# Optimization experiments

Measured on AMD Instinct MI355X. Metric: run time of the kernel, lower is better.

## Reference

```python
"""One inference step of a hybrid diffusion / flow-matching backbone (DEPTH layers, shared weights).

Each layer: adaLN modulation (shift/scale/gate from SiLU(cond) @ w_mod), sandwich RMSNorm, a
parallel-branch token mixer (A: GQA with per-head q/k RMSNorm and 2-D axial rotary; B: bidirectional
multi-scale retention, chunkwise-recurrent; C: multi-head latent attention with low-rank KV and a
decoupled 2-D rotary key) fed by ONE combined input projection, branch outputs projected to D_MODEL,
merged by per-channel sigmoid gates, then one output projection; then a squared-ReLU MLP.
Context tokens are an un-noised prefix through the same weights: modulated by c_ctx, they read only
context; latent tokens read latent + all context keys in one softmax, and retention scans over latent
start from the final context states of the same direction.

Inputs:
  x_prompt (BATCH, SEQ, D_MODEL)             context tokens of new requests (group i)
  x_sample (DEC_BATCH, DEC_SEQ, D_MODEL)     noisy latent tokens, 64-wide grid (group ii)
  c        (DEC_BATCH, D_MODEL)              conditioning vectors of group ii
  cache_attn_k / cache_attn_v (DEC_BATCH, DEPTH, PAST_LEN, A_KV_HEADS, HEAD_DIM)
  state_ret_fwd / state_ret_bwd (DEC_BATCH, DEPTH, B_HEADS, B_QK_DIM, B_V_DIM)
  cache_mla_ckv   (DEC_BATCH, DEPTH, PAST_LEN, C_KV_RANK)
  cache_mla_krope (DEC_BATCH, DEPTH, PAST_LEN, C_ROPE_DIM)
  c_ctx (D_MODEL,) learned context modulation vector; then per-layer weights stacked on a DEPTH axis.
Output tuple:
  (y_prompt (BATCH, SEQ, D_MODEL), y_sample (DEC_BATCH, DEC_SEQ, D_MODEL),
   new_attn_k (BATCH, DEPTH, SEQ, A_KV_HEADS, HEAD_DIM), new_attn_v (same),
   new_ret_fwd (BATCH, DEPTH, B_HEADS, B_QK_DIM, B_V_DIM), new_ret_bwd (same),
   new_mla_ckv (BATCH, DEPTH, SEQ, C_KV_RANK), new_mla_krope (BATCH, DEPTH, SEQ, C_ROPE_DIM))
"""
import jax, jax.numpy as jnp
from jax import lax

D_MODEL = 2048
BATCH = 16
SEQ = 256
DEPTH = 4
DEC_BATCH = 2
DEC_SEQ = 4096
PAST_LEN = 512

GRID_W = 64
HEAD_DIM = 128
ROPE_THETA = 10000.0
EPS = 1e-6
Q_BLOCK = 128
A_HEADS = 8
A_KV_HEADS = 2
B_HEADS = 4
B_QK_DIM = 128
B_V_DIM = 256
B_CHUNK = 128
C_HEADS = 8
C_Q_RANK = 512
C_KV_RANK = 256
C_NOPE_DIM = 128
C_ROPE_DIM = 64
C_V_DIM = 128
D_FF = 4 * D_MODEL
N_BRANCH = 3
A_Q_W = A_HEADS * HEAD_DIM
A_KV_W = A_KV_HEADS * HEAD_DIM
B_QK_W = B_HEADS * B_QK_DIM
B_V_W = B_HEADS * B_V_DIM
GATE_W = N_BRANCH * D_MODEL
IN_WIDTH = A_Q_W + 2 * A_KV_W + 2 * B_QK_W + 2 * B_V_W + C_Q_RANK + C_KV_RANK + C_ROPE_DIM + GATE_W


def rms_norm(x, g):
    xf = x.astype(jnp.float32)
    y = xf * lax.rsqrt(jnp.mean(xf * xf, axis=-1, keepdims=True) + EPS)
    return (y * g.astype(jnp.float32)).astype(x.dtype)


def grid_positions(n_tokens):
    rows = n_tokens // GRID_W
    row = jnp.repeat(jnp.arange(rows, dtype=jnp.int32), GRID_W)
    col = jnp.tile(jnp.arange(GRID_W, dtype=jnp.int32), rows)
    return row, col


def rope_1d(x, pos):
    half = x.shape[-1] // 2
    inv = ROPE_THETA ** (-jnp.arange(half, dtype=jnp.float32) / half)
    ang = pos.astype(jnp.float32)[:, None] * inv[None, :]
    cos = jnp.cos(ang)[None, :, None, :]
    sin = jnp.sin(ang)[None, :, None, :]
    x1 = x[..., :half].astype(jnp.float32)
    x2 = x[..., half:].astype(jnp.float32)
    return jnp.concatenate([x1 * cos - x2 * sin, x2 * cos + x1 * sin], axis=-1).astype(x.dtype)


def rope_2d(x, row, col):
    h = x.shape[-1] // 2
    return jnp.concatenate([rope_1d(x[..., :h], row), rope_1d(x[..., h:], col)], axis=-1)


def block_attention(q, k, v, scale):
    b, nq, hq, dq = q.shape
    g = k.shape[2]
    rep = hq // g
    nblk = nq // Q_BLOCK
    qb = q.reshape(b, nblk, Q_BLOCK, g, rep, dq).transpose(1, 0, 2, 3, 4, 5)

    def one_block(qblk):
        s = jnp.einsum('bqgrd,bkgd->bgrqk', qblk, k, preferred_element_type=jnp.float32) * scale
        p = jax.nn.softmax(s, axis=-1).astype(v.dtype)
        return jnp.einsum('bgrqk,bkge->bqgre', p, v)

    o = lax.map(one_block, qb)
    return o.transpose(1, 0, 2, 3, 4, 5).reshape(b, nq, hq, v.shape[-1])


def retention_scan(q, k, v, log_gamma, s0):
    b, n, h, dk = q.shape
    dv = v.shape[-1]
    nc = n // B_CHUNK
    qc = q.reshape(b, nc, B_CHUNK, h, dk).astype(jnp.float32)
    kc = k.reshape(b, nc, B_CHUNK, h, dk).astype(jnp.float32) * (dk ** -0.5)
    vc = v.reshape(b, nc, B_CHUNK, h, dv).astype(jnp.float32)
    lg = log_gamma.astype(jnp.float32)
    idx = jnp.arange(B_CHUNK, dtype=jnp.float32)
    diff = idx[:, None] - idx[None, :]
    decay_in = jnp.where(diff[None] >= 0, jnp.exp(jnp.maximum(diff, 0.0)[None] * lg[:, None, None]), 0.0)
    q_decay = jnp.exp((idx + 1.0)[None, :] * lg[:, None])
    k_decay = jnp.exp((B_CHUNK - 1.0 - idx)[None, :] * lg[:, None])
    chunk_decay = jnp.exp(B_CHUNK * lg)
    scores = jnp.einsum('bnihd,bnjhd->bnhij', qc, kc) * decay_in
    o_inner = jnp.einsum('bnhij,bnjhe->bnihe', scores, vc)
    kv = jnp.einsum('bnjhd,hj,bnjhe->bnhde', kc, k_decay, vc)

    def step(s, kv_n):
        return chunk_decay[None, :, None, None] * s + kv_n, s

    s_final, s_prev = lax.scan(step, s0.astype(jnp.float32), jnp.moveaxis(kv, 1, 0))
    s_prev = jnp.moveaxis(s_prev, 0, 1)
    o_cross = jnp.einsum('bnihd,bnhde->bnihe', qc, s_prev) * q_decay.T[None, None, :, :, None]
    o = (o_inner + o_cross).reshape(b, n, h, dv).astype(v.dtype)
    return o, s_final


def bidir_retention(q, k, v, lg_f, lg_b, s0_f, s0_b):
    o_f, s_f = retention_scan(q, k, v, lg_f, s0_f)
    o_b, s_b = retention_scan(q[:, ::-1], k[:, ::-1], v[:, ::-1], lg_b, s0_b)
    return o_f + o_b[:, ::-1], s_f, s_b


def mixer(h, p, pos, ctx):
    b, n, _ = h.shape
    widths = [A_Q_W, A_KV_W, A_KV_W, B_QK_W, B_QK_W, B_V_W, B_V_W, C_Q_RANK, C_KV_RANK, C_ROPE_DIM]
    offsets = []
    acc = 0
    for w in widths:
        acc += w
        offsets.append(acc)
    proj = h @ p['w_in']
    a_q, a_k, a_v, b_q, b_k, b_v, b_g, c_ql, c_kvl, c_kr, gates = jnp.split(proj, offsets, axis=-1)

    a_q = rms_norm(a_q.reshape(b, n, A_HEADS, HEAD_DIM), p['attn_q_norm'])
    a_k = rms_norm(a_k.reshape(b, n, A_KV_HEADS, HEAD_DIM), p['attn_k_norm'])
    a_v = a_v.reshape(b, n, A_KV_HEADS, HEAD_DIM)
    b_q = b_q.reshape(b, n, B_HEADS, B_QK_DIM)
    b_k = b_k.reshape(b, n, B_HEADS, B_QK_DIM)
    b_v = b_v.reshape(b, n, B_HEADS, B_V_DIM)
    lg_f = jax.nn.log_sigmoid(p['ret_decay_fwd'].astype(jnp.float32))
    lg_b = jax.nn.log_sigmoid(p['ret_decay_bwd'].astype(jnp.float32))
    cq = rms_norm(c_ql, p['mla_q_norm']) @ p['w_mla_uq']
    cq = cq.reshape(b, n, C_HEADS, C_NOPE_DIM + C_ROPE_DIM)
    q_nope, q_rope = cq[..., :C_NOPE_DIM], cq[..., C_NOPE_DIM:]
    ckv = rms_norm(c_kvl, p['mla_kv_norm'])
    krope = c_kr

    if pos is None:
        keys_a, vals_a = a_k, a_v
        s0_f = jnp.zeros((b, B_HEADS, B_QK_DIM, B_V_DIM), jnp.float32)
        s0_b = s0_f
        ckv_all, krope_all = ckv, krope
    else:
        row, col = pos
        ctx_k, ctx_v, s0_f, s0_b, ctx_ckv, ctx_krope = ctx
        a_q = rope_2d(a_q, row, col)
        keys_a = jnp.concatenate([rope_2d(a_k, row, col), ctx_k.astype(a_k.dtype)], axis=1)
        vals_a = jnp.concatenate([a_v, ctx_v.astype(a_v.dtype)], axis=1)
        b_q = rope_2d(b_q, row, col)
        b_k = rope_2d(b_k, row, col)
        q_rope = rope_2d(q_rope, row, col)
        krope_lat = rope_2d(krope[:, :, None, :], row, col)[:, :, 0, :]
        ckv_all = jnp.concatenate([ckv, ctx_ckv.astype(ckv.dtype)], axis=1)
        krope_all = jnp.concatenate([krope_lat, ctx_krope.astype(krope.dtype)], axis=1)

    o_a = block_attention(a_q, keys_a, vals_a, HEAD_DIM ** -0.5).reshape(b, n, A_Q_W)

    o_b, s_f, s_b = bidir_retention(b_q, b_k, b_v, lg_f, lg_b, s0_f, s0_b)
    o_b = rms_norm(o_b, p['ret_gn'].reshape(B_HEADS, B_V_DIM)).reshape(b, n, B_V_W)
    o_b = jax.nn.silu(b_g) * o_b

    nk = ckv_all.shape[1]
    kv_up = (ckv_all @ p['w_mla_ukv']).reshape(b, nk, C_HEADS, C_NOPE_DIM + C_V_DIM)
    k_nope, v_c = kv_up[..., :C_NOPE_DIM], kv_up[..., C_NOPE_DIM:]
    k_c = jnp.concatenate([k_nope, jnp.broadcast_to(krope_all[:, :, None, :], (b, nk, C_HEADS, C_ROPE_DIM))], axis=-1)
    q_c = jnp.concatenate([q_nope, q_rope], axis=-1)
    o_c = block_attention(q_c, k_c, v_c, (C_NOPE_DIM + C_ROPE_DIM) ** -0.5).reshape(b, n, C_HEADS * C_V_DIM)

    g = jax.nn.sigmoid(gates.reshape(b, n, N_BRANCH, D_MODEL))
    merged = (g[:, :, 0] * (o_a @ p['w_branch_a'])
              + g[:, :, 1] * (o_b @ p['w_branch_b'])
              + g[:, :, 2] * (o_c @ p['w_branch_c']))
    out = merged @ p['w_out']
    if pos is None:
        return out, (a_k, a_v, s_f, s_b, ckv, krope)
    return out, None


def layer(x, mod, p, pos, ctx):
    shift1, scale1, gate1, shift2, scale2, gate2 = jnp.split(mod[:, None, :].astype(x.dtype), 6, axis=-1)
    h = rms_norm(x, p['g_pre_mix']) * (1.0 + scale1) + shift1
    m, new_ctx = mixer(h, p, pos, ctx)
    x = x + gate1 * rms_norm(m, p['g_post_mix'])
    h = rms_norm(x, p['g_pre_mlp']) * (1.0 + scale2) + shift2
    f = jnp.square(jax.nn.relu(h @ p['w_mlp_up'])) @ p['w_mlp_down']
    x = x + gate2 * rms_norm(f, p['g_post_mlp'])
    return x, new_ctx


def _normal(k, shape, scale):
    return jax.random.normal(k, shape, jnp.float32) * scale


def setup_inputs(seed: int = 0) -> dict:
    key = jax.random.key(seed)
    ks = jax.random.split(key, 40)
    D = D_MODEL
    base_decay = jnp.log(2.0 ** (5.0 + jnp.arange(B_HEADS, dtype=jnp.float32)) - 1.0)
    return {
        'x_prompt': _normal(ks[0], (BATCH, SEQ, D), 1.0),
        'x_sample': _normal(ks[1], (DEC_BATCH, DEC_SEQ, D), 1.0),
        'c': _normal(ks[2], (DEC_BATCH, D), 1.0),
        'cache_attn_k': _normal(ks[3], (DEC_BATCH, DEPTH, PAST_LEN, A_KV_HEADS, HEAD_DIM), 1.0),
        'cache_attn_v': _normal(ks[4], (DEC_BATCH, DEPTH, PAST_LEN, A_KV_HEADS, HEAD_DIM), 1.0),
        'state_ret_fwd': _normal(ks[5], (DEC_BATCH, DEPTH, B_HEADS, B_QK_DIM, B_V_DIM), 0.3),
        'state_ret_bwd': _normal(ks[6], (DEC_BATCH, DEPTH, B_HEADS, B_QK_DIM, B_V_DIM), 0.3),
        'cache_mla_ckv': _normal(ks[7], (DEC_BATCH, DEPTH, PAST_LEN, C_KV_RANK), 1.0),
        'cache_mla_krope': _normal(ks[8], (DEC_BATCH, DEPTH, PAST_LEN, C_ROPE_DIM), 1.0),
        'c_ctx': _normal(ks[9], (D,), 1.0),
        'w_mod': _normal(ks[10], (DEPTH, D, 6 * D), 0.5 * D ** -0.5),
        'b_mod': _normal(ks[11], (DEPTH, 6 * D), 0.02),
        'g_pre_mix': 1.0 + _normal(ks[12], (DEPTH, D), 0.02),
        'g_post_mix': 1.0 + _normal(ks[13], (DEPTH, D), 0.02),
        'g_pre_mlp': 1.0 + _normal(ks[14], (DEPTH, D), 0.02),
        'g_post_mlp': 1.0 + _normal(ks[15], (DEPTH, D), 0.02),
        'w_in': _normal(ks[16], (DEPTH, D, IN_WIDTH), D ** -0.5),
        'attn_q_norm': 1.0 + _normal(ks[17], (DEPTH, HEAD_DIM), 0.02),
        'attn_k_norm': 1.0 + _normal(ks[18], (DEPTH, HEAD_DIM), 0.02),
        'ret_decay_fwd': base_decay[None, :] + _normal(ks[19], (DEPTH, B_HEADS), 0.1),
        'ret_decay_bwd': base_decay[None, :] + _normal(ks[20], (DEPTH, B_HEADS), 0.1),
        'ret_gn': 1.0 + _normal(ks[21], (DEPTH, B_V_W), 0.02),
        'mla_q_norm': 1.0 + _normal(ks[22], (DEPTH, C_Q_RANK), 0.02),
        'mla_kv_norm': 1.0 + _normal(ks[23], (DEPTH, C_KV_RANK), 0.02),
        'w_mla_uq': _normal(ks[24], (DEPTH, C_Q_RANK, C_HEADS * (C_NOPE_DIM + C_ROPE_DIM)), C_Q_RANK ** -0.5),
        'w_mla_ukv': _normal(ks[25], (DEPTH, C_KV_RANK, C_HEADS * (C_NOPE_DIM + C_V_DIM)), C_KV_RANK ** -0.5),
        'w_branch_a': _normal(ks[26], (DEPTH, A_Q_W, D), A_Q_W ** -0.5),
        'w_branch_b': _normal(ks[27], (DEPTH, B_V_W, D), B_V_W ** -0.5),
        'w_branch_c': _normal(ks[28], (DEPTH, C_HEADS * C_V_DIM, D), (C_HEADS * C_V_DIM) ** -0.5),
        'w_out': _normal(ks[29], (DEPTH, D, D), D ** -0.5),
        'w_mlp_up': _normal(ks[30], (DEPTH, D, D_FF), D ** -0.5),
        'w_mlp_down': _normal(ks[31], (DEPTH, D_FF, D), D_FF ** -0.5),
    }


def reference(x_prompt, x_sample, c, cache_attn_k, cache_attn_v, state_ret_fwd, state_ret_bwd,
              cache_mla_ckv, cache_mla_krope, c_ctx, w_mod, b_mod, g_pre_mix, g_post_mix,
              g_pre_mlp, g_post_mlp, w_in, attn_q_norm, attn_k_norm, ret_decay_fwd, ret_decay_bwd,
              ret_gn, mla_q_norm, mla_kv_norm, w_mla_uq, w_mla_ukv, w_branch_a, w_branch_b,
              w_branch_c, w_out, w_mlp_up, w_mlp_down):
    row, col = grid_positions(x_sample.shape[1])
    y_p = x_prompt
    y_s = x_sample
    ak_l, av_l, sf_l, sb_l, ckv_l, kr_l = [], [], [], [], [], []
    for l in range(DEPTH):
        p = {
            'g_pre_mix': g_pre_mix[l], 'g_post_mix': g_post_mix[l],
            'g_pre_mlp': g_pre_mlp[l], 'g_post_mlp': g_post_mlp[l],
            'w_in': w_in[l], 'attn_q_norm': attn_q_norm[l], 'attn_k_norm': attn_k_norm[l],
            'ret_decay_fwd': ret_decay_fwd[l], 'ret_decay_bwd': ret_decay_bwd[l], 'ret_gn': ret_gn[l],
            'mla_q_norm': mla_q_norm[l], 'mla_kv_norm': mla_kv_norm[l],
            'w_mla_uq': w_mla_uq[l], 'w_mla_ukv': w_mla_ukv[l],
            'w_branch_a': w_branch_a[l], 'w_branch_b': w_branch_b[l], 'w_branch_c': w_branch_c[l],
            'w_out': w_out[l], 'w_mlp_up': w_mlp_up[l], 'w_mlp_down': w_mlp_down[l],
        }
        mod_ctx = (jax.nn.silu(c_ctx) @ w_mod[l] + b_mod[l])[None, :]
        y_p, (ak, av, sf, sb, ckv, kr) = layer(y_p, mod_ctx, p, None, None)
        ak_l.append(ak); av_l.append(av); sf_l.append(sf); sb_l.append(sb); ckv_l.append(ckv); kr_l.append(kr)
        mod_lat = jax.nn.silu(c) @ w_mod[l] + b_mod[l]
        ctx = (cache_attn_k[:, l], cache_attn_v[:, l], state_ret_fwd[:, l], state_ret_bwd[:, l],
               cache_mla_ckv[:, l], cache_mla_krope[:, l])
        y_s, _ = layer(y_s, mod_lat, p, (row, col), ctx)
    new_attn_k = jnp.stack(ak_l, axis=1)
    new_attn_v = jnp.stack(av_l, axis=1)
    new_ret_fwd = jnp.stack(sf_l, axis=1)
    new_ret_bwd = jnp.stack(sb_l, axis=1)
    new_mla_ckv = jnp.stack(ckv_l, axis=1)
    new_mla_krope = jnp.stack(kr_l, axis=1)
    return (y_p, y_s, new_attn_k, new_attn_v, new_ret_fwd, new_ret_bwd, new_mla_ckv, new_mla_krope)
```

## Files before the change

kernel.hip:

```cpp
#include <hip/hip_runtime.h>
#include <cstdio>
#include <cstdint>

#define LAS __attribute__((address_space(3)))
#define GAS __attribute__((address_space(1)))
typedef unsigned short bf16_t;
typedef short bf16x8 __attribute__((ext_vector_type(8)));
typedef short s16x4 __attribute__((ext_vector_type(4)));
typedef float f32x4 __attribute__((ext_vector_type(4)));
typedef float f32x2 __attribute__((ext_vector_type(2)));
typedef float f32x16 __attribute__((ext_vector_type(16)));
typedef unsigned u32x4 __attribute__((ext_vector_type(4)));
typedef unsigned u32x2 __attribute__((ext_vector_type(2)));

constexpr int DM = 2048, NCTX = 4096, NLAT = 8192, NTOK = 12288, DEPTH = 4, DFF = 8192;
constexpr int NPROJ = 11776;
constexpr int C_AQ = 0, C_AK = 1024, C_AV = 1280, C_BQ = 1536, C_BK = 2048, C_BV = 2560, C_BG = 3584, C_CQL = 4608, C_CKV = 5120, C_CKR = 5376, C_GATE = 5632;
constexpr int NALL = 13312;
constexpr int KVL = 4608;
constexpr float EPS = 1e-6f;
constexpr int NWAVES = 8, NTHR = 512;

constexpr size_t WS_CTL = 0, CTL_BYTES = 1u << 20;
constexpr size_t WS_MOD = CTL_BYTES;
constexpr size_t WS_WIN = 2u << 20;
constexpr size_t SZ_WIN = (size_t)NPROJ * DM * 2;
constexpr size_t WS_WUQ = WS_WIN + 4 * SZ_WIN;
constexpr size_t SZ_WUQ = (size_t)1536 * 512 * 2;
constexpr size_t WS_WUKV = WS_WUQ + 4 * SZ_WUQ;
constexpr size_t SZ_WUKV = (size_t)2048 * 256 * 2;
constexpr size_t WS_WBR = WS_WUKV + 4 * SZ_WUKV;
constexpr size_t SZ_WBR1 = (size_t)2048 * 1024 * 2;
constexpr size_t WS_WOUT = WS_WBR + 12 * SZ_WBR1;
constexpr size_t SZ_WOUT = (size_t)2048 * 2048 * 2;
constexpr size_t WS_WUP = WS_WOUT + 4 * SZ_WOUT;
constexpr size_t SZ_WUP = (size_t)8192 * 2048 * 2;
constexpr size_t WS_WDN = WS_WUP + 4 * SZ_WUP;
constexpr size_t WS_H = WS_WDN + 4 * SZ_WUP;
constexpr size_t WS_PROJ = WS_H + (size_t)NTOK * DM * 2;
constexpr size_t WS_KA = WS_PROJ + (size_t)NTOK * NPROJ * 2;
constexpr size_t WS_VA = WS_KA + (size_t)NALL * 256 * 2;
constexpr size_t WS_CKV = WS_VA + (size_t)NALL * 256 * 2;
constexpr size_t WS_KROPE = WS_CKV + (size_t)NALL * 256 * 2;
constexpr size_t WS_CQ = WS_KROPE + (size_t)NALL * 64 * 2;
constexpr size_t WS_KVUP = WS_CQ + (size_t)NTOK * 1536 * 2;
constexpr size_t WS_OABC = WS_KVUP + (size_t)NALL * 2048 * 2;
constexpr size_t SZ_O1 = (size_t)NTOK * 1024 * 2;
constexpr size_t WS_MERGED = WS_OABC + 3 * SZ_O1;
constexpr size_t WS_PART = WS_MERGED + (size_t)NTOK * DM * 2;
constexpr size_t SZ_PART1 = (size_t)NTOK * DM * 4;
constexpr size_t WS_END = WS_PART + 2 * SZ_PART1;
constexpr size_t RET_ST = 32768;
constexpr size_t WS_RKV = WS_PART;
constexpr size_t WS_RS = WS_PART + (size_t)96 * 4 * 2 * RET_ST * 4;
static_assert(WS_RS + (size_t)96 * 4 * 2 * RET_ST * 2 <= WS_END, "ws map");

constexpr int LDS_BYTES = 147456;
constexpr int LDSCTL_OFF = 131072;
constexpr int LDS_RS_OFF = 131072 + 1024;

__device__ __forceinline__ unsigned cvt_pk_bf16(float lo, float hi) { unsigned r; asm volatile("v_cvt_pk_bf16_f32 %0, %1, %2" : "=v"(r) : "v"(lo), "v"(hi)); return r; }
__device__ __forceinline__ float bf_lo(unsigned u) { return __uint_as_float(u << 16); }
__device__ __forceinline__ float bf_hi(unsigned u) { return __uint_as_float(u & 0xffff0000u); }
template <int X> __device__ __forceinline__ float swz_xor(float v) { return __int_as_float(__builtin_amdgcn_ds_swizzle(__float_as_int(v), 0x1f | (X << 10))); }
__device__ __forceinline__ float wave_sum(float v) {
    v += swz_xor<1>(v); v += swz_xor<2>(v); v += swz_xor<4>(v); v += swz_xor<8>(v); v += swz_xor<16>(v);
    auto rr = __builtin_amdgcn_permlane32_swap(__float_as_uint(v), __float_as_uint(v), false, false);
    return __uint_as_float(rr[0]) + __uint_as_float(rr[1]);
}
__device__ __forceinline__ float fast_exp(float x) { return __builtin_amdgcn_exp2f(x * 1.4426950408889634f); }
__device__ __forceinline__ float sigmoidf_(float x) { return __builtin_amdgcn_rcpf(1.0f + fast_exp(-x)); }
__device__ __forceinline__ float siluf_(float x) { return x * sigmoidf_(x); }
#define LDS_WAIT() asm volatile("s_waitcnt lgkmcnt(0)" ::: "memory")
#define VM_WAIT() asm volatile("s_waitcnt vmcnt(0)" ::: "memory")

#define XB_TMO      128
#define XB_XCNT(j)  (256  + 64 * (j))
#define XB_XSUB(j)  (1280 + 64 * (j))
#define XB_XGEN(j)  (2304 + 64 * (j))
#define XB_TOP      3328
#define XB_TOPGEN   3392
#define XCD_BAR_WORDS 3456
#define XB_SPIN_CAP (1u << 22)
__device__ __forceinline__ unsigned xb_ld(unsigned* p)              { return __hip_atomic_load(p, __ATOMIC_RELAXED, __HIP_MEMORY_SCOPE_AGENT); }
__device__ __forceinline__ unsigned xb_add(unsigned* p, unsigned v) { return __hip_atomic_fetch_add(p, v, __ATOMIC_RELAXED, __HIP_MEMORY_SCOPE_AGENT); }
__device__ __forceinline__ unsigned xb_xcc_id() { return (unsigned)__builtin_amdgcn_s_getreg((3 << 11) | 20) & 0xFu; }
#define XB_SPIN(cond, bar) do { unsigned _sp = 0; while (cond) { __builtin_amdgcn_s_sleep(1); \
    if ((++_sp & 255u) == 0u) { if (xb_ld(&(bar)[XB_TMO])) break; if (_sp > XB_SPIN_CAP) { atomicAdd(&(bar)[XB_TMO], 1u); break; } } } } while (0)
struct XcdBarrier { unsigned* bar; unsigned x; volatile LAS unsigned* st; };
__device__ __forceinline__ XcdBarrier xcd_barrier_post(unsigned* bar, volatile LAS unsigned* st) {
    XcdBarrier b; b.bar = bar; b.x = xb_xcc_id(); b.st = st;
    if (threadIdx.x == 0) (void)xb_add(&bar[XB_XCNT(b.x)], 1u);
    return b;
}
__device__ __forceinline__ void xcd_barrier_complete(unsigned* bar, unsigned x, unsigned& nloc, unsigned& nx) {
    const unsigned G = gridDim.x * gridDim.y * gridDim.z;
    unsigned sum, cnt, mine, sp = 0u;
    for (;;) {
        sum = 0u; cnt = 0u; mine = 0u;
#pragma unroll
        for (unsigned j = 0; j < 16; ++j) { const unsigned c = xb_ld(&bar[XB_XCNT(j)]); sum += c; cnt += (c > 0u) ? 1u : 0u; mine = (j == x) ? c : mine; }
        if (sum == G) break;
        __builtin_amdgcn_s_sleep(1);
        if ((++sp & 255u) == 0u) { if (xb_ld(&bar[XB_TMO])) break; if (sp > XB_SPIN_CAP) { atomicAdd(&bar[XB_TMO], 1u); break; } }
    }
    nloc = mine > 0u ? mine : 1u; nx = cnt > 0u ? cnt : 1u;
}
__device__ __forceinline__ void xcd_barrier(const XcdBarrier& b, const bool leader) {
    asm volatile("s_waitcnt vmcnt(0)" ::: "memory");
    __syncthreads();
    if (leader) {
        unsigned* bar = b.bar;
        __builtin_amdgcn_s_waitcnt(0);
        unsigned nloc = b.st[0], nx = b.st[1];
        if (nloc == 0u) { xcd_barrier_complete(bar, b.x, nloc, nx); b.st[0] = nloc; b.st[1] = nx; }
        const unsigned old = xb_add(&bar[XB_XSUB(b.x)], 1u);
        const unsigned gen = old / nloc;
        if (old + 1u == (gen + 1u) * nloc) {
            __builtin_amdgcn_fence(__ATOMIC_RELEASE, "agent");
            asm volatile("s_waitcnt vmcnt(0)" ::: "memory");
            const unsigned og = xb_add(&bar[XB_TOP], 1u);
            const unsigned tg = og / nx;
            if (og + 1u == (tg + 1u) * nx) xb_add(&bar[XB_TOPGEN], 1u);
            else XB_SPIN(xb_ld(&bar[XB_TOPGEN]) == tg, bar);
            __builtin_amdgcn_fence(__ATOMIC_ACQUIRE, "agent");
            xb_add(&bar[XB_XGEN(b.x)], 1u);
            asm volatile("s_waitcnt vmcnt(0)" ::: "memory");
        } else {
            XB_SPIN(xb_ld(&bar[XB_XGEN(b.x)]) == gen, bar);
            __builtin_amdgcn_fence(__ATOMIC_ACQUIRE, "agent");
            asm volatile("s_waitcnt vmcnt(0)" ::: "memory");
        }
    }
    __syncthreads();
}

namespace pg8 {
constexpr int BM = 256, BK = 64, HALF = 128, HTB = HALF * BK * 2, STAGE_BYTES = 8 * HTB, NXCD = 8, WGM = 8;
__host__ __device__ __forceinline__ int lds_byte(int r, int c) { const int st = (r >> 4) * 2 + (c >> 5), rr = r & 15, cc = c & 31, ob = rr * 64 + cc * 2; return st * 1024 + (ob ^ (((ob >> 9) & 1) << 5)); }
__host__ __device__ __forceinline__ void stage_rc(int b, int& R, int& C) { const int st = b / 1024, sb = b % 1024, swz = sb ^ (((sb >> 9) & 1) << 5); R = (st >> 1) * 16 + swz / 64; C = (st & 1) * 32 + (swz % 64) / 2; }
__host__ __device__ __forceinline__ int perm32(int rho) { const int n = rho >> 4, i = rho & 15; return 8 * (i >> 2) + 4 * n + (i & 3); }

struct Unit { int pm, pn, z; };
template <int M, int N, int NZ, bool ZINNER>
__device__ __forceinline__ bool next_unit(int k, int G, int c, Unit& u) {
    constexpr int nM = M / BM, nN = N / BM, nNx = ZINNER ? nN : nN * NZ, nwg = nM * nNx;
    int i, z;
    if (ZINNER) { i = k / NZ; z = k - i * NZ; } else { i = k; z = 0; }
    const int L = i * G + c; if (L >= nwg) return false;
    int wgid = L; { constexpr int q = nwg / NXCD, r = nwg % NXCD; const int xcd = wgid % NXCD, off = wgid / NXCD; wgid = (xcd < r ? xcd * (q + 1) : r * (q + 1) + (xcd - r) * q) + off; }
    constexpr int nig = WGM * nNx; const int gid = wgid / nig, fm = gid * WGM, gsz = (nM - fm) < WGM ? (nM - fm) : WGM;
    u.pm = fm + ((wgid % nig) % gsz); const int pnx = (wgid % nig) / gsz;
    if (ZINNER) { u.pn = pnx; u.z = z; } else { u.z = pnx / nN; u.pn = pnx - u.z * nN; }
    return true;
}

template <int ACT  > struct EpiBf16 {
    static constexpr bool PERM = true;
    bf16_t* O; int ldc;
    __device__ __forceinline__ void operator()(const f32x4 (&acc)[2][2][4][2], const Unit& u, int wr, int wc, int fr, int fq) const {
        const int row0 = u.pm * BM + wr * 64 + fr; const int col0 = u.pn * BM + wc * 32 + 8 * fq;
#pragma unroll
        for (int ai = 0; ai < 2; ++ai)
#pragma unroll
            for (int m = 0; m < 4; ++m) { bf16_t* rowp = O + (size_t)(row0 + ai * HALF + m * 16) * ldc + col0;
#pragma unroll
                for (int bj = 0; bj < 2; ++bj) { f32x4 v0 = acc[ai][bj][m][0], v1 = acc[ai][bj][m][1];
                    if (ACT == 1) {
#pragma unroll
                        for (int j = 0; j < 4; ++j) { const float a = fmaxf(v0[j], 0.f), b = fmaxf(v1[j], 0.f); v0[j] = a * a; v1[j] = b * b; } }
                    u32x4 w; w.x = cvt_pk_bf16(v0[0], v0[1]); w.y = cvt_pk_bf16(v0[2], v0[3]); w.z = cvt_pk_bf16(v1[0], v1[1]); w.w = cvt_pk_bf16(v1[2], v1[3]);
                    *(u32x4*)(rowp + bj * HALF) = w; } }
    }
};
struct EpiF32Z {
    static constexpr bool PERM = false;
    float* C; int ldc; size_t zstride;
    __device__ __forceinline__ void operator()(const f32x4 (&acc)[2][2][4][2], const Unit& u, int wr, int wc, int fr, int fq) const {
        const int row0 = u.pm * BM + wr * 64 + fr, col0 = u.pn * BM + wc * 32 + 4 * fq; float* Cz = C + (size_t)u.z * zstride;
#pragma unroll
        for (int ai = 0; ai < 2; ++ai)
#pragma unroll
            for (int m = 0; m < 4; ++m) { float* rowp = Cz + (size_t)(row0 + ai * HALF + m * 16) * ldc + col0;
#pragma unroll
                for (int bj = 0; bj < 2; ++bj)
#pragma unroll
                    for (int n = 0; n < 2; ++n) *(f32x4*)(rowp + bj * HALF + n * 16) = acc[ai][bj][m][n]; }
    }
};
struct EpiBranch {
    static constexpr bool PERM = true;
    const bf16_t* gates; int ldg;
    float* scr; bf16_t* O;
    __device__ __forceinline__ void operator()(const f32x4 (&acc)[2][2][4][2], const Unit& u, int wr, int wc, int fr, int fq) const {
        const int row0 = u.pm * BM + wr * 64 + fr; const int col0 = u.pn * BM + wc * 32 + 8 * fq;
#pragma unroll
        for (int ai = 0; ai < 2; ++ai)
#pragma unroll
            for (int m = 0; m < 4; ++m) { const size_t row = (size_t)(row0 + ai * HALF + m * 16);
#pragma unroll
                for (int bj = 0; bj < 2; ++bj) { const int col = col0 + bj * HALF;
                    const u32x4 g = *(const u32x4*)(gates + row * ldg + (size_t)u.z * 2048 + col);
                    f32x4 v0 = acc[ai][bj][m][0], v1 = acc[ai][bj][m][1];
                    v0[0] *= sigmoidf_(bf_lo(g.x)); v0[1] *= sigmoidf_(bf_hi(g.x)); v0[2] *= sigmoidf_(bf_lo(g.y)); v0[3] *= sigmoidf_(bf_hi(g.y));
                    v1[0] *= sigmoidf_(bf_lo(g.z)); v1[1] *= sigmoidf_(bf_hi(g.z)); v1[2] *= sigmoidf_(bf_lo(g.w)); v1[3] *= sigmoidf_(bf_hi(g.w));
                    float* sp = scr + row * 2048 + col;
                    if (u.z != 0) { v0 += *(const f32x4*)sp; v1 += *(const f32x4*)(sp + 4); }
                    if (u.z != 2) { *(f32x4*)sp = v0; *(f32x4*)(sp + 4) = v1; }
                    else { u32x4 w; w.x = cvt_pk_bf16(v0[0], v0[1]); w.y = cvt_pk_bf16(v0[2], v0[3]); w.z = cvt_pk_bf16(v1[0], v1[1]); w.w = cvt_pk_bf16(v1[2], v1[3]);
                        *(u32x4*)(O + row * 2048 + col) = w; } } }
    }
};

template <class Epi, int M, int N, int LDA, int LDB, int KU, int NZ, bool ZINNER, size_t AZS, size_t BZS, bool ALIGN_EPI = true>
__device__ __forceinline__ void gemm_phase(LAS unsigned char* lds, const int tid, const void* Aptr, const void* Bptr, int G, int c, const Epi& E) {
    const char* const Abase = (const char*)Aptr; const char* const Bbase = (const char*)Bptr;
    const int wid = __builtin_amdgcn_readfirstlane(tid >> 6), lane = tid & 63, wr = wid >> 2, wc = wid & 3, fr = lane & 15, fq = lane >> 4;
    constexpr int nt = KU / BK;
    unsigned voffA[2], voffB[2];
#pragma unroll
    for (int i = 0; i < 2; ++i) { int R, C; stage_rc(tid * 16 + i * 8192, R, C); const int Rb = Epi::PERM ? ((R & ~31) + perm32(R & 31)) : R;
        voffA[i] = (unsigned)(R * LDA + C) * 2u; voffB[i] = (unsigned)(Rb * LDB + C) * 2u; }
    constexpr size_t kstep = (size_t)(BK * 2);
    constexpr size_t hstepA = (size_t)HALF * LDA * 2, hstepB = (size_t)HALF * LDB * 2;
    constexpr size_t tstepA = 2 * hstepA, tstepB = 2 * hstepB;
    const unsigned ldsw = (unsigned)wid * 1024u;
    const int aoff = lds_byte(wr * 64 + fr, fq * 8), boff = lds_byte(wc * 32 + fr, fq * 8);
#define PG8_SA(b, h) (((b) * 2 + (h)) * HTB)
#define PG8_SB(b, h) ((4 + (b) * 2 + (h)) * HTB)
#define PG8_STAGE(bufoff, gbase, voff) do { _Pragma("unroll") for (int _i = 0; _i < 2; ++_i) \
        __builtin_amdgcn_global_load_lds((const unsigned*)((const char*)(gbase) + (voff)[_i]), (LAS unsigned*)(lds + (bufoff) + ldsw + _i * 8192), 16, 0, 0); } while (0)
#define PG8_LDA(dst, b, h) do { _Pragma("unroll") for (int m = 0; m < 4; ++m) _Pragma("unroll") for (int k = 0; k < 2; ++k) dst[m][k] = *(const LAS bf16x8*)(lds + PG8_SA(b, h) + aoff + m * 2048 + k * 1024); } while (0)
#define PG8_LDB(dst, b, h) do { _Pragma("unroll") for (int n = 0; n < 2; ++n) _Pragma("unroll") for (int k = 0; k < 2; ++k) dst[n][k] = *(const LAS bf16x8*)(lds + PG8_SB(b, h) + boff + n * 2048 + k * 1024); } while (0)
#define PG8_MMA(ai, bj, At, Bt) do { __builtin_amdgcn_s_setprio(1); _Pragma("unroll") for (int m = 0; m < 4; ++m) _Pragma("unroll") for (int n = 0; n < 2; ++n) _Pragma("unroll") for (int k = 0; k < 2; ++k) \
        acc[ai][bj][m][n] = __builtin_amdgcn_mfma_f32_16x16x32_bf16(Bt[n][k], At[m][k], acc[ai][bj][m][n], 0, 0, 0); __builtin_amdgcn_s_setprio(0); } while (0)
#define PG8_WAIT_V(n) asm volatile("s_waitcnt vmcnt(" #n ")" ::: "memory")
#define PG8_WAIT_L(n) asm volatile("s_waitcnt lgkmcnt(" #n ")" ::: "memory")
#define PG8_BAR __builtin_amdgcn_s_barrier()
#define PG8_SCHED __builtin_amdgcn_sched_barrier(0)
    Unit cur, nxt; int ui = 0;
    if (!next_unit<M, N, NZ, ZINNER>(0, G, c, cur)) return;
    f32x4 acc[2][2][4][2];
#pragma unroll
    for (int a = 0; a < 2; ++a)
#pragma unroll
        for (int b = 0; b < 2; ++b)
#pragma unroll
            for (int m = 0; m < 4; ++m)
#pragma unroll
                for (int n = 0; n < 2; ++n) acc[a][b][m][n] = (f32x4){0.f, 0.f, 0.f, 0.f};
    bf16x8 At[4][2], B0[2][2], B1[2][2];
    const char* cA = Abase + (size_t)cur.z * AZS + (size_t)cur.pm * tstepA; const char* cB = Bbase + (size_t)cur.z * BZS + (size_t)cur.pn * tstepB;
    PG8_STAGE(PG8_SB(0, 0), cB, voffB); PG8_STAGE(PG8_SB(0, 1), cB + hstepB, voffB); PG8_STAGE(PG8_SA(0, 0), cA, voffA); PG8_STAGE(PG8_SA(0, 1), cA + hstepA, voffA);
    if (wr == 1) PG8_BAR;
    PG8_WAIT_V(2); PG8_BAR;
    PG8_STAGE(PG8_SB(1, 0), cB + kstep, voffB); PG8_STAGE(PG8_SA(1, 0), cA + kstep, voffA); PG8_STAGE(PG8_SB(1, 1), cB + hstepB + kstep, voffB);
    PG8_WAIT_V(6); PG8_BAR;
    for (;;) {
        const bool has_next = next_unit<M, N, NZ, ZINNER>(ui + 1, G, c, nxt);
        const char* nA = has_next ? Abase + (size_t)nxt.z * AZS + (size_t)nxt.pm * tstepA : cA; const char* nB = has_next ? Bbase + (size_t)nxt.z * BZS + (size_t)nxt.pn * tstepB : cB;
#pragma nounroll
        for (int t = 0; t < nt; t += 2) {
            const bool last = (t == nt - 2);
            const char* a1 = cA + (size_t)(t + 1) * kstep;
            const char* a2 = last ? nA : cA + (size_t)(t + 2) * kstep; const char* b2 = last ? nB : cB + (size_t)(t + 2) * kstep;
            const char* a3 = a2 + kstep; const char* b3 = b2 + kstep;
            PG8_LDB(B0, 0, 0); PG8_LDB(B1, 0, 1); PG8_SCHED; PG8_LDA(At, 0, 0); PG8_STAGE(PG8_SA(1, 1), a1 + hstepA, voffA);
            PG8_WAIT_V(8); PG8_WAIT_L(0); PG8_BAR; PG8_MMA(0, 0, At, B0); PG8_MMA(0, 1, At, B1); PG8_BAR; PG8_SCHED;
            PG8_LDA(At, 0, 1); PG8_STAGE(PG8_SB(0, 0), b2, voffB); PG8_STAGE(PG8_SB(0, 1), b2 + hstepB, voffB); PG8_STAGE(PG8_SA(0, 0), a2, voffA);
            PG8_WAIT_V(8); PG8_WAIT_L(0); PG8_BAR; PG8_MMA(1, 0, At, B0); PG8_MMA(1, 1, At, B1); PG8_BAR; PG8_SCHED;
            PG8_LDB(B0, 1, 0); PG8_LDB(B1, 1, 1); PG8_SCHED; PG8_LDA(At, 1, 0); PG8_STAGE(PG8_SA(0, 1), a2 + hstepA, voffA);
            PG8_WAIT_V(8); PG8_WAIT_L(0); PG8_BAR; PG8_MMA(0, 0, At, B0); PG8_MMA(0, 1, At, B1); PG8_BAR; PG8_SCHED;
            PG8_LDA(At, 1, 1); PG8_STAGE(PG8_SB(1, 0), b3, voffB); PG8_STAGE(PG8_SB(1, 1), b3 + hstepB, voffB); PG8_STAGE(PG8_SA(1, 0), a3, voffA);
            PG8_WAIT_V(8); PG8_WAIT_L(0); PG8_BAR; PG8_MMA(1, 0, At, B0); PG8_MMA(1, 1, At, B1); PG8_BAR; PG8_SCHED;
        }
        if constexpr (ALIGN_EPI) { if (wr == 0) PG8_BAR; }
        E(acc, cur, wr, wc, fr, fq);
        if (!has_next) break;
#pragma unroll
        for (int a = 0; a < 2; ++a)
#pragma unroll
            for (int b = 0; b < 2; ++b)
#pragma unroll
                for (int m = 0; m < 4; ++m)
#pragma unroll
                    for (int n = 0; n < 2; ++n) acc[a][b][m][n] = (f32x4){0.f, 0.f, 0.f, 0.f};
        cur = nxt; cA = nA; cB = nB; ++ui;
        if constexpr (ALIGN_EPI) { if (wr == 1) PG8_BAR; }
    }
    PG8_WAIT_V(0);
    if constexpr (!ALIGN_EPI) { if (wr == 0) PG8_BAR; }
    PG8_BAR;
#undef PG8_SA
#undef PG8_SB
#undef PG8_STAGE
#undef PG8_LDA
#undef PG8_LDB
#undef PG8_MMA
#undef PG8_WAIT_V
#undef PG8_WAIT_L
#undef PG8_BAR
#undef PG8_SCHED
}
}

namespace att {
constexpr int NW = 8, QBLK = 32, KVBLK = 64;
constexpr int SHM_T = KVBLK * 128 * 2;
#define KSWZ(row, colB) ((row) * 256 + ((colB) ^ (((row) & 7) << 4)))
#define SBAR() __builtin_amdgcn_sched_barrier(0)
__device__ __forceinline__ int crow(int r, int hi) { return (r & 3) + 8 * (r >> 2) + 4 * hi; }
__device__ __forceinline__ int v_st(int k, int c) { const int kk = (k & ~0xC) | ((k & 4) << 1) | ((k & 8) >> 1); return ((kk >> 3) * 4 + (c >> 5)) * 512 + ((kk & 7) * 32 + (c & 31)) * 2; }
__device__ __forceinline__ int v_rd_base(int lane) { return ((lane & 3) << 3) | (((lane >> 2) & 3) << 6) | (((lane >> 4) & 1) << 5) | (((lane >> 5) & 1) << 8); }
constexpr int v_rd_off(int d0, int ks, int half) { return d0 * 512 + ks * 4096 + half * 2048; }
template <int OFF> __device__ __forceinline__ s16x4 tr_read(int vb) {
    s16x4 r; asm volatile("ds_read_b64_tr_b16 %0, %1 offset:%2" : "=&v"(r) : "v"(vb), "i"(OFF) : "memory"); return r;
}
#define PKLH(L, H) (bf16x8){L[0], L[1], L[2], L[3], H[0], H[1], H[2], H[3]}
template <int D0> __device__ __forceinline__ void pv_one(f32x16& od, int vb, bf16x8 pa0, bf16x8 pa1, bf16x8 pa2, bf16x8 pa3) {
    const s16x4 l0 = tr_read<v_rd_off(D0, 0, 0)>(vb), h0 = tr_read<v_rd_off(D0, 0, 1)>(vb), l1 = tr_read<v_rd_off(D0, 1, 0)>(vb), h1 = tr_read<v_rd_off(D0, 1, 1)>(vb);
    const s16x4 l2 = tr_read<v_rd_off(D0, 2, 0)>(vb), h2 = tr_read<v_rd_off(D0, 2, 1)>(vb), l3 = tr_read<v_rd_off(D0, 3, 0)>(vb), h3 = tr_read<v_rd_off(D0, 3, 1)>(vb);
    asm volatile("s_waitcnt lgkmcnt(0)" ::: "memory"); SBAR();
    od = __builtin_amdgcn_mfma_f32_32x32x16_bf16(pa0, PKLH(l0, h0), od, 0, 0, 0);
    od = __builtin_amdgcn_mfma_f32_32x32x16_bf16(pa1, PKLH(l1, h1), od, 0, 0, 0);
    od = __builtin_amdgcn_mfma_f32_32x32x16_bf16(pa2, PKLH(l2, h2), od, 0, 0, 0);
    od = __builtin_amdgcn_mfma_f32_32x32x16_bf16(pa3, PKLH(l3, h3), od, 0, 0, 0);
}
__device__ __forceinline__ void pv_d0(f32x16* o, int vb, bf16x8 pa0, bf16x8 pa1, bf16x8 pa2, bf16x8 pa3) {
    pv_one<0>(o[0], vb, pa0, pa1, pa2, pa3); pv_one<1>(o[1], vb, pa0, pa1, pa2, pa3); pv_one<2>(o[2], vb, pa0, pa1, pa2, pa3); pv_one<3>(o[3], vb, pa0, pa1, pa2, pa3);
}
__device__ __forceinline__ void p_to_frags(const f32x16& p0, const f32x16& p1, bf16x8& pa0, bf16x8& pa1, bf16x8& pa2, bf16x8& pa3) {
#define PK4(P, BASE, OUT) do { unsigned a0 = cvt_pk_bf16(P[BASE + 0], P[BASE + 1]), a1 = cvt_pk_bf16(P[BASE + 2], P[BASE + 3]);   \
    unsigned b0 = cvt_pk_bf16(P[BASE + 4], P[BASE + 5]), b1 = cvt_pk_bf16(P[BASE + 6], P[BASE + 7]);                              \
    auto r0 = __builtin_amdgcn_permlane32_swap(a0, b0, false, false); auto r1 = __builtin_amdgcn_permlane32_swap(a1, b1, false, false); \
    u32x4 w = {r0[0], r1[0], r0[1], r1[1]}; OUT = *reinterpret_cast<bf16x8*>(&w); } while (0)
    PK4(p0, 0, pa0); PK4(p0, 8, pa1); PK4(p1, 0, pa2); PK4(p1, 8, pa3);
#undef PK4
}
template <int DQK> struct Cfg { static constexpr float SCALE = DQK == 128 ? 0.088388347648318440f : 0.072168783648703220f; static constexpr float THR = 8.f; };
template <int DQK>
__device__ __forceinline__ void partialSM(f32x16& p0, f32x16& p1, float& m_reg, float& mn, float& alpha) {
    constexpr float SCALE = Cfg<DQK>::SCALE, THR = Cfg<DQK>::THR;
    constexpr float C = SCALE * 1.4426950408889634f;
    float pmax = p0[0];
#pragma unroll
    for (int r = 1; r < 16; ++r) pmax = fmaxf(pmax, p0[r]);
#pragma unroll
    for (int r = 0; r < 16; ++r) pmax = fmaxf(pmax, p1[r]);
    { auto rr = __builtin_amdgcn_permlane32_swap(__float_as_uint(pmax), __float_as_uint(pmax), false, false);
      pmax = fmaxf(__uint_as_float(rr[0]), __uint_as_float(rr[1])); }
    if (__builtin_expect(__all(pmax - m_reg <= THR / SCALE), 1)) { mn = m_reg; alpha = 1.f; }
    else { mn = fmaxf(m_reg, pmax); alpha = __builtin_amdgcn_exp2f((m_reg - mn) * C); m_reg = mn; }
    float mnC = -mn * C;
#pragma unroll
    for (int r = 0; r < 16; ++r) p0[r] = fmaf(p0[r], C, mnC);
#pragma unroll
    for (int r = 0; r < 16; ++r) p1[r] = fmaf(p1[r], C, mnC);
#pragma unroll
    for (int r = 0; r < 16; ++r) p0[r] = __builtin_amdgcn_exp2f(p0[r]);
}
__device__ __forceinline__ void finishSM(f32x16& p0, f32x16& p1, float alpha, float& l_reg, bf16x8& pa0, bf16x8& pa1, bf16x8& pa2, bf16x8& pa3) {
#pragma unroll
    for (int r = 0; r < 16; ++r) p1[r] = __builtin_amdgcn_exp2f(p1[r]);
    float ps = 0;
#pragma unroll
    for (int r = 0; r < 16; ++r) ps += p0[r];
#pragma unroll
    for (int r = 0; r < 16; ++r) ps += p1[r];
    { auto rr = __builtin_amdgcn_permlane32_swap(__float_as_uint(ps), __float_as_uint(ps), false, false);
      ps = __uint_as_float(rr[0]) + __uint_as_float(rr[1]); }
    l_reg = l_reg * alpha + ps;
    p_to_frags(p0, p1, pa0, pa1, pa2, pa3);
}
template <int DQK>
__device__ __forceinline__ void qkt(f32x16& p0, f32x16& p1, const LAS char* Ks, const LAS char* Rs, const bf16x8* qr, int r32, int hi) {
    p0 = f32x16{}; p1 = f32x16{};
#pragma unroll
    for (int d0 = 0; d0 < 8; ++d0) { const int cb = (d0 * 16 + hi * 8) * 2;
        const bf16x8 b0 = *reinterpret_cast<const LAS bf16x8*>(Ks + KSWZ(r32, cb));
        const bf16x8 b1 = *reinterpret_cast<const LAS bf16x8*>(Ks + KSWZ(32 + r32, cb));
        p0 = __builtin_amdgcn_mfma_f32_32x32x16_bf16(b0, qr[d0], p0, 0, 0, 0);
        p1 = __builtin_amdgcn_mfma_f32_32x32x16_bf16(b1, qr[d0], p1, 0, 0, 0); }
    if constexpr (DQK == 192) {
#pragma unroll
        for (int d0 = 0; d0 < 4; ++d0) { const int cb = (d0 * 16 + hi * 8) * 2;
            const bf16x8 b0 = *reinterpret_cast<const LAS bf16x8*>(Rs + KSWZ(r32, cb));
            const bf16x8 b1 = *reinterpret_cast<const LAS bf16x8*>(Rs + KSWZ(32 + r32, cb));
            p0 = __builtin_amdgcn_mfma_f32_32x32x16_bf16(b0, qr[8 + d0], p0, 0, 0, 0);
            p1 = __builtin_amdgcn_mfma_f32_32x32x16_bf16(b1, qr[8 + d0], p1, 0, 0, 0); }
    }
}
template <int DQK> constexpr int attn_lds_bytes() { return 4 * SHM_T + (DQK == 192 ? 2 * SHM_T : 0) + NW * 64 * 4; }

template <int DQK, int LDQ, int LDK, int LDV, int LDO>
__device__ __forceinline__ void attn_body(const bf16_t* __restrict__ Qb, const bf16_t* __restrict__ Kh, const bf16_t* __restrict__ Rh, const bf16_t* __restrict__ Vh,
                                          bf16_t* __restrict__ Ob, int seq, LAS char* lds, const int tid) {
    constexpr int ND = DQK / 16;
    const int wid = tid >> 6, lane = tid & 63, r32 = lane & 31, hi = lane >> 5;
    LAS char* V_lds = lds; LAS char* K_lds = lds + 2 * SHM_T; LAS char* R_lds = lds + 4 * SHM_T;
    LAS float* wsl = (LAS float*)(lds + 4 * SHM_T + (DQK == 192 ? 2 * SHM_T : 0)) + wid * 64; LAS float* li_l = wsl; LAS float* al_l = wsl + 32;
    float m_reg = -1e30f, l_reg = 0; f32x16 o[4] = {}; bf16x8 qr[ND];
    const bf16_t* Qw = Qb + (long)(wid * QBLK + r32) * LDQ + hi * 8;
#pragma unroll
    for (int d0 = 0; d0 < ND; ++d0) qr[d0] = *reinterpret_cast<const bf16x8*>(Qw + d0 * 16);
    const int sr = tid >> 4, sc = (tid & 15) * 8, vst0 = v_st(sr, sc), vst1 = v_st(32 + sr, sc);
    const int rr = tid >> 3, rc = (tid & 7) * 8;
    const int vb0 = (int)(uintptr_t)V_lds + v_rd_base(lane);
    struct { bf16x8 vs0, vs1, ks0, ks1, rs; } sr_[2];
#define SLOAD(i, k0) do { sr_[i].vs0 = *reinterpret_cast<const bf16x8*>(&Vh[(long)((k0) + sr) * LDV + sc]); sr_[i].vs1 = *reinterpret_cast<const bf16x8*>(&Vh[(long)((k0) + 32 + sr) * LDV + sc]); \
    sr_[i].ks0 = *reinterpret_cast<const bf16x8*>(&Kh[(long)((k0) + sr) * LDK + sc]); sr_[i].ks1 = *reinterpret_cast<const bf16x8*>(&Kh[(long)((k0) + 32 + sr) * LDK + sc]); \
    if constexpr (DQK == 192) sr_[i].rs = *reinterpret_cast<const bf16x8*>(&Rh[(long)((k0) + rr) * 64 + rc]); } while (0)
#define SWRITE(b, i) do { *(LAS bf16x8*)(V_lds + (b) * SHM_T + vst0) = sr_[i].vs0; *(LAS bf16x8*)(V_lds + (b) * SHM_T + vst1) = sr_[i].vs1; const int kc = sc * 2; \
    *(LAS bf16x8*)(K_lds + (b) * SHM_T + KSWZ(sr, kc)) = sr_[i].ks0; *(LAS bf16x8*)(K_lds + (b) * SHM_T + KSWZ(32 + sr, kc)) = sr_[i].ks1; \
    if constexpr (DQK == 192) *(LAS bf16x8*)(R_lds + (b) * SHM_T + KSWZ(rr, rc * 2)) = sr_[i].rs; } while (0)
#define SWAIT() do { if constexpr (DQK == 192) asm volatile("s_waitcnt vmcnt(5)" ::: "memory"); else asm volatile("s_waitcnt vmcnt(4)" ::: "memory"); } while (0)
#define RESC(a) do { if (__any((a) < 1.f)) { if (hi == 0) al_l[r32] = (a); asm volatile("s_waitcnt lgkmcnt(0)" ::: "memory"); \
    _Pragma("unroll") for (int d = 0; d < 4; ++d) _Pragma("unroll") for (int r = 0; r < 16; ++r) o[d][r] *= al_l[crow(r, hi)]; } } while (0)
    f32x16 pA0, pA1, pB0, pB1; float mnA, mnB, alA, alB; bf16x8 pa0, pa1, pa2, pa3; const int NT = seq / KVBLK;
    constexpr int SE = 0, SO = 1;
    SLOAD(SE, 0); asm volatile("s_waitcnt vmcnt(0)" ::: "memory"); SWRITE(0, SE); __syncthreads();
    qkt<DQK>(pA0, pA1, K_lds, R_lds, qr, r32, hi); partialSM<DQK>(pA0, pA1, m_reg, mnA, alA);
    SLOAD(SO, KVBLK); if (2 < NT) SLOAD(SE, 2 * KVBLK);
    SWAIT(); SWRITE(1, SO); __syncthreads();
    for (int j = 1; j + 1 < NT; j += 2) {
        SBAR(); qkt<DQK>(pB0, pB1, K_lds + SHM_T, R_lds + SHM_T, qr, r32, hi);
        finishSM(pA0, pA1, alA, l_reg, pa0, pa1, pa2, pa3); SBAR();
        SLOAD(SO, (j + 2) * KVBLK); SBAR();
        pv_d0(o, vb0, pa0, pa1, pa2, pa3); partialSM<DQK>(pB0, pB1, m_reg, mnB, alB);
        __syncthreads(); SWAIT(); SWRITE(0, SE);
        RESC(alB); __syncthreads();
        SBAR(); qkt<DQK>(pA0, pA1, K_lds, R_lds, qr, r32, hi);
        finishSM(pB0, pB1, alB, l_reg, pa0, pa1, pa2, pa3); SBAR();
        if (j + 3 < NT) SLOAD(SE, (j + 3) * KVBLK); SBAR();
        pv_d0(o, vb0 + SHM_T, pa0, pa1, pa2, pa3); partialSM<DQK>(pA0, pA1, m_reg, mnA, alA);
        __syncthreads(); SWAIT(); SWRITE(1, SO);
        RESC(alA); __syncthreads();
    }
    SBAR(); qkt<DQK>(pB0, pB1, K_lds + SHM_T, R_lds + SHM_T, qr, r32, hi);
    finishSM(pA0, pA1, alA, l_reg, pa0, pa1, pa2, pa3); SBAR();
    pv_d0(o, vb0, pa0, pa1, pa2, pa3); partialSM<DQK>(pB0, pB1, m_reg, mnB, alB);
    __syncthreads(); RESC(alB);
    finishSM(pB0, pB1, alB, l_reg, pa0, pa1, pa2, pa3); SBAR();
    pv_d0(o, vb0 + SHM_T, pa0, pa1, pa2, pa3);
    if (hi == 0) li_l[r32] = l_reg; asm volatile("s_waitcnt lgkmcnt(0)" ::: "memory");
    float rli[16];
#pragma unroll
    for (int r = 0; r < 16; ++r) rli[r] = __builtin_amdgcn_rcpf(li_l[crow(r, hi)]);
    bf16_t* Ow = Ob + (long)(wid * QBLK) * LDO;
#pragma unroll
    for (int r = 0; r < 16; ++r) { const int orow = crow(r, hi);
#pragma unroll
        for (int d0 = 0; d0 < 4; ++d0) Ow[(long)orow * LDO + d0 * 32 + r32] = (bf16_t)(cvt_pk_bf16(o[d0][r] * rli[r], 0.f) & 0xffffu); }
    __syncthreads();
#undef SLOAD
#undef SWRITE
#undef SWAIT
#undef RESC
}
template <int DQK, int LDQ, int LDK, int LDV, int LDO>
__device__ __forceinline__ void attn_simple(const bf16_t* __restrict__ Qb, const bf16_t* __restrict__ Kh, const bf16_t* __restrict__ Rh, const bf16_t* __restrict__ Vh,
                                            bf16_t* __restrict__ Ob, int seq, LAS char* lds, const int tid) {
    constexpr int ND = DQK / 16;
    const int wid = tid >> 6, lane = tid & 63, r32 = lane & 31, hi = lane >> 5;
    LAS char* V_lds = lds; LAS char* K_lds = lds + 2 * SHM_T; LAS char* R_lds = lds + 4 * SHM_T;
    LAS float* wsl = (LAS float*)(lds + 4 * SHM_T + (DQK == 192 ? 2 * SHM_T : 0)) + wid * 64; LAS float* li_l = wsl; LAS float* al_l = wsl + 32;
    float m_reg = -1e30f, l_reg = 0; f32x16 o[4] = {}; bf16x8 qr[ND];
    const bf16_t* Qw = Qb + (long)(wid * QBLK + r32) * LDQ + hi * 8;
#pragma unroll
    for (int d0 = 0; d0 < ND; ++d0) qr[d0] = *reinterpret_cast<const bf16x8*>(Qw + d0 * 16);
    const int sr = tid >> 4, sc = (tid & 15) * 8, vst0 = v_st(sr, sc), vst1 = v_st(32 + sr, sc);
    const int rr = tid >> 3, rc = (tid & 7) * 8;
    const int vb0 = (int)(uintptr_t)V_lds + v_rd_base(lane);
    bf16x8 vs0, vs1, ks0, ks1, rs;
#define SLOAD(k0) do { vs0 = *reinterpret_cast<const bf16x8*>(&Vh[(long)((k0) + sr) * LDV + sc]); vs1 = *reinterpret_cast<const bf16x8*>(&Vh[(long)((k0) + 32 + sr) * LDV + sc]); \
    ks0 = *reinterpret_cast<const bf16x8*>(&Kh[(long)((k0) + sr) * LDK + sc]); ks1 = *reinterpret_cast<const bf16x8*>(&Kh[(long)((k0) + 32 + sr) * LDK + sc]); \
    if constexpr (DQK == 192) rs = *reinterpret_cast<const bf16x8*>(&Rh[(long)((k0) + rr) * 64 + rc]); } while (0)
#define SWRITE(b) do { *(LAS bf16x8*)(V_lds + (b) * SHM_T + vst0) = vs0; *(LAS bf16x8*)(V_lds + (b) * SHM_T + vst1) = vs1; const int kc = sc * 2; \
    *(LAS bf16x8*)(K_lds + (b) * SHM_T + KSWZ(sr, kc)) = ks0; *(LAS bf16x8*)(K_lds + (b) * SHM_T + KSWZ(32 + sr, kc)) = ks1; \
    if constexpr (DQK == 192) *(LAS bf16x8*)(R_lds + (b) * SHM_T + KSWZ(rr, rc * 2)) = rs; } while (0)
    const int NT = seq / KVBLK;
    SLOAD(0); asm volatile("s_waitcnt vmcnt(0)" ::: "memory"); SWRITE(0); __syncthreads();
    if (1 < NT) SLOAD(KVBLK);
    for (int j = 0; j < NT; ++j) {
        const int b = j & 1;
        f32x16 p0, p1; float mn, alpha; bf16x8 pa0, pa1, pa2, pa3;
        qkt<DQK>(p0, p1, K_lds + b * SHM_T, R_lds + b * SHM_T, qr, r32, hi);
        partialSM<DQK>(p0, p1, m_reg, mn, alpha);
        if (__any(alpha < 1.f)) { if (hi == 0) al_l[r32] = alpha; asm volatile("s_waitcnt lgkmcnt(0)" ::: "memory");
#pragma unroll
            for (int d = 0; d < 4; ++d)
#pragma unroll
                for (int r = 0; r < 16; ++r) o[d][r] *= al_l[crow(r, hi)]; }
        finishSM(p0, p1, alpha, l_reg, pa0, pa1, pa2, pa3);
        if (j + 1 < NT) SWRITE(b ^ 1);
        if (j + 2 < NT) SLOAD((j + 2) * KVBLK);
        pv_d0(o, vb0 + b * SHM_T, pa0, pa1, pa2, pa3);
        __syncthreads();
    }
    if (hi == 0) li_l[r32] = l_reg; asm volatile("s_waitcnt lgkmcnt(0)" ::: "memory");
    float rli[16];
#pragma unroll
    for (int r = 0; r < 16; ++r) rli[r] = __builtin_amdgcn_rcpf(li_l[crow(r, hi)]);
    bf16_t* Ow = Ob + (long)(wid * QBLK) * LDO;
#pragma unroll
    for (int r = 0; r < 16; ++r) { const int orow = crow(r, hi);
#pragma unroll
        for (int d0 = 0; d0 < 4; ++d0) Ow[(long)orow * LDO + d0 * 32 + r32] = (bf16_t)(cvt_pk_bf16(o[d0][r] * rli[r], 0.f) & 0xffffu); }
    __syncthreads();
#undef SLOAD
#undef SWRITE
}
}

struct Params {
    const float* in[32];
    float* out; unsigned char* ws;
    int ph_lo, ph_hi;
};
enum { I_XP = 0, I_XS, I_C, I_CAK, I_CAV, I_SRF, I_SRB, I_CCKV, I_CKR, I_CCTX, I_WMOD, I_BMOD, I_GPMIX, I_GPOMIX, I_GPMLP, I_GPOMLP, I_WIN, I_AQN, I_AKN, I_RDF, I_RDB, I_RGN,
       I_MQN, I_MKVN, I_WUQ, I_WUKV, I_WBA, I_WBB, I_WBC, I_WOUT, I_WUP, I_WDN };
constexpr size_t O_YP = 0, O_YS = 8388608, O_NAK = 25165824, O_NAV = O_NAK + 4194304, O_NRF = O_NAV + 4194304, O_NRB = O_NRF + 8388608, O_NCKV = O_NRB + 8388608, O_NKR = O_NCKV + 4194304, O_END = O_NKR + 1048576;

typedef const __attribute__((address_space(4))) Params CParams;
struct Ctx {
    LAS unsigned char* lds; int tid, lane, wave, bid, G;
    CParams* p;
};

__device__ __forceinline__ void transpose_item(const float* W, int K, int N, bf16_t* WT, int n_shift_from, int n_shift, LAS float* scr, int item, int lane) {
    const int nblk = N / 32, kb = item / nblk, nb = item - kb * nblk, k0 = 64 * kb, n0 = 32 * nb;
#pragma unroll 8
    for (int i = 0; i < 32; ++i) { const int kk = 2 * i + (lane >> 5); scr[kk * 33 + (lane & 31)] = W[(size_t)(k0 + kk) * N + n0 + (lane & 31)]; }
    LDS_WAIT(); asm volatile("" ::: "memory");
    const int c = lane & 7; const int r0 = n0 + (n0 >= n_shift_from ? n_shift : 0);
#pragma unroll
    for (int j = 0; j < 4; ++j) { const int n = (lane >> 3) + 8 * j; const LAS float* s = scr + (8 * c) * 33 + n;
        u32x4 o; o.x = cvt_pk_bf16(s[0 * 33], s[1 * 33]); o.y = cvt_pk_bf16(s[2 * 33], s[3 * 33]); o.z = cvt_pk_bf16(s[4 * 33], s[5 * 33]); o.w = cvt_pk_bf16(s[6 * 33], s[7 * 33]);
        *(u32x4*)(WT + (size_t)(r0 + n) * K + k0 + 8 * c) = o; }
    LDS_WAIT(); asm volatile("" ::: "memory");
}
__device__ __forceinline__ void phase_prologue(const Ctx& F) {
    CParams& P = *F.p; unsigned char* ws = P.ws;
    {
        LAS float* sv = (LAS float*)F.lds;
        LAS float* red = (LAS float*)(F.lds + 32768);
        for (int i = F.tid; i < 3 * 2048; i += NTHR) { const int v = i >> 11, k = i & 2047; const float x = (v == 0) ? P.in[I_CCTX][k] : P.in[I_C][(v - 1) * 2048 + k]; sv[i] = siluf_(x); }
        __syncthreads();
        float* MOD = (float*)(ws + WS_MOD);
        const int c4 = F.tid & 15, kq = F.tid >> 4;
        for (int it = F.bid; it < 4 * 192; it += F.G) {
            const int l = it / 192, cg = it - l * 192;
            const float* w = P.in[I_WMOD] + (size_t)l * 2048 * 12288 + cg * 64 + c4 * 4;
            f32x4 a0 = {0, 0, 0, 0}, a1 = a0, a2 = a0;
#pragma unroll 8
            for (int kk = 0; kk < 64; ++kk) { const int k = kq + 32 * kk; const f32x4 wv = *(const f32x4*)(w + (size_t)k * 12288);
                a0 += wv * sv[k]; a1 += wv * sv[2048 + k]; a2 += wv * sv[4096 + k]; }
#pragma unroll
            for (int j = 0; j < 4; ++j) { red[(kq * 3 + 0) * 64 + c4 * 4 + j] = a0[j]; red[(kq * 3 + 1) * 64 + c4 * 4 + j] = a1[j]; red[(kq * 3 + 2) * 64 + c4 * 4 + j] = a2[j]; }
            __syncthreads();
            if (F.tid < 192) { const int v = F.tid >> 6, col = F.tid & 63; float s = 0.f;
#pragma unroll 8
                for (int q = 0; q < 32; ++q) s += red[(q * 3 + v) * 64 + col];
                MOD[((size_t)l * 3 + v) * 12288 + cg * 64 + col] = s + P.in[I_BMOD][(size_t)l * 12288 + cg * 64 + col]; }
            __syncthreads();
        }
    }
    {
        LAS float* scr = (LAS float*)(F.lds + F.wave * 16384);
        const int gw = F.bid * NWAVES + F.wave, NGW = F.G * NWAVES;
        constexpr int I_IN = 32 * 362, I_UQ = 8 * 48, I_UKV = 4 * 64, I_BR = 16 * 64, I_OUT = 32 * 64, I_UP = 32 * 256, I_DN = 128 * 64;
        constexpr int PER_L = I_IN + I_UQ + I_UKV + 3 * I_BR + I_OUT + I_UP + I_DN;
        for (int it = gw; it < 4 * PER_L; it += NGW) {
            const int l = it / PER_L; int r = it - l * PER_L;
            if (r < I_IN) { transpose_item(P.in[I_WIN] + (size_t)l * 2048 * 11584, 2048, 11584, (bf16_t*)(ws + WS_WIN + l * SZ_WIN), 5440, 192, scr, r, F.lane); continue; } r -= I_IN;
            if (r < I_UQ) { transpose_item(P.in[I_WUQ] + (size_t)l * 512 * 1536, 512, 1536, (bf16_t*)(ws + WS_WUQ + l * SZ_WUQ), 1 << 30, 0, scr, r, F.lane); continue; } r -= I_UQ;
            if (r < I_UKV) { transpose_item(P.in[I_WUKV] + (size_t)l * 256 * 2048, 256, 2048, (bf16_t*)(ws + WS_WUKV + l * SZ_WUKV), 1 << 30, 0, scr, r, F.lane); continue; } r -= I_UKV;
            if (r < 3 * I_BR) { const int z = r / I_BR; r -= z * I_BR; transpose_item(P.in[I_WBA + z] + (size_t)l * 1024 * 2048, 1024, 2048, (bf16_t*)(ws + WS_WBR + (l * 3 + z) * SZ_WBR1), 1 << 30, 0, scr, r, F.lane); continue; } r -= 3 * I_BR;
            if (r < I_OUT) { transpose_item(P.in[I_WOUT] + (size_t)l * 2048 * 2048, 2048, 2048, (bf16_t*)(ws + WS_WOUT + l * SZ_WOUT), 1 << 30, 0, scr, r, F.lane); continue; } r -= I_OUT;
            if (r < I_UP) { transpose_item(P.in[I_WUP] + (size_t)l * 2048 * 8192, 2048, 8192, (bf16_t*)(ws + WS_WUP + l * SZ_WUP), 1 << 30, 0, scr, r, F.lane); continue; } r -= I_UP;
            transpose_item(P.in[I_WDN] + (size_t)l * 8192 * 2048, 8192, 2048, (bf16_t*)(ws + WS_WDN + l * SZ_WUP), 1 << 30, 0, scr, r, F.lane);
        }
    }
}

__device__ __forceinline__ void norm_phase(const Ctx& F, const float* xin_ctx, const float* xin_lat, const float* o0, const float* o1, float* X, bf16_t* H,
                                           const float* modA, int gate_off, const float* gA, const float* modB, int scale_off, int shift_off, const float* gB) {
    const int gw = F.bid * NWAVES + F.wave, NGW = F.G * NWAVES;
    for (int r = gw; r < NTOK; r += NGW) {
        const int v = r < NCTX ? 0 : 1 + ((r - NCTX) >> 12);
        const float* xr = r < NCTX ? xin_ctx + (size_t)r * DM : xin_lat + (size_t)(r - NCTX) * DM;
        f32x4 x[8];
#pragma unroll
        for (int j = 0; j < 8; ++j) x[j] = *(const f32x4*)(xr + (F.lane + 64 * j) * 4);
        if (o0) {
            f32x4 o[8]; float ss = 0.f;
#pragma unroll
            for (int j = 0; j < 8; ++j) { o[j] = *(const f32x4*)(o0 + (size_t)r * DM + (F.lane + 64 * j) * 4) + *(const f32x4*)(o1 + (size_t)r * DM + (F.lane + 64 * j) * 4);
                ss += (o[j][0] * o[j][0] + o[j][1] * o[j][1]) + (o[j][2] * o[j][2] + o[j][3] * o[j][3]); }
            const float rs = 1.0f / sqrtf(wave_sum(ss) * (1.0f / DM) + EPS);
#pragma unroll
            for (int j = 0; j < 8; ++j) { const int c = (F.lane + 64 * j) * 4; const f32x4 ga = *(const f32x4*)(gA + c), gt = *(const f32x4*)(modA + (size_t)v * 12288 + gate_off + c);
                x[j] += gt * (o[j] * rs * ga); }
        }
#pragma unroll
        for (int j = 0; j < 8; ++j) *(f32x4*)(X + (size_t)r * DM + (F.lane + 64 * j) * 4) = x[j];
        if (gB) {
            float ss = 0.f;
#pragma unroll
            for (int j = 0; j < 8; ++j) ss += (x[j][0] * x[j][0] + x[j][1] * x[j][1]) + (x[j][2] * x[j][2] + x[j][3] * x[j][3]);
            const float rs = 1.0f / sqrtf(wave_sum(ss) * (1.0f / DM) + EPS);
#pragma unroll
            for (int j = 0; j < 8; ++j) { const int c = (F.lane + 64 * j) * 4; const f32x4 gb = *(const f32x4*)(gB + c);
                const f32x4 sc = *(const f32x4*)(modB + (size_t)v * 12288 + scale_off + c), sh = *(const f32x4*)(modB + (size_t)v * 12288 + shift_off + c);
                const f32x4 h = (x[j] * rs * gb) * (sc + 1.0f) + sh;
                u32x2 w; w.x = cvt_pk_bf16(h[0], h[1]); w.y = cvt_pk_bf16(h[2], h[3]);
                *(u32x2*)(H + (size_t)r * DM + c) = w; }
        }
    }
}

__device__ __forceinline__ void rope128(float& y0, float& y1, int lane, int prow, int pcol) {
    const float p0 = swz_xor<16>(y0), p1 = swz_xor<16>(y1);
    const int within = (2 * lane) & 63, i0 = within & 31; const bool second = (lane & 16) != 0; const float pos = (float)((lane >> 5) ? pcol : prow);
    const float r0 = pos * __builtin_amdgcn_exp2f(-(float)i0 * (13.287712379549449f / 32.0f)) * 0.15915494309189535f;
    const float r1 = pos * __builtin_amdgcn_exp2f(-(float)(i0 + 1) * (13.287712379549449f / 32.0f)) * 0.15915494309189535f;
    const float c0 = __builtin_amdgcn_cosf(r0), s0 = __builtin_amdgcn_sinf(r0), c1 = __builtin_amdgcn_cosf(r1), s1 = __builtin_amdgcn_sinf(r1);
    y0 = second ? (y0 * c0 + p0 * s0) : (y0 * c0 - p0 * s0);
    y1 = second ? (y1 * c1 + p1 * s1) : (y1 * c1 - p1 * s1);
}
__device__ __forceinline__ void rope64(float& y0, float& y1, int g, int prow, int pcol) {
    const float p0 = swz_xor<8>(y0), p1 = swz_xor<8>(y1);
    const int within = (2 * g) & 31, i0 = within & 15; const bool second = (g & 8) != 0; const float pos = (float)((g >> 4) ? pcol : prow);
    const float r0 = pos * __builtin_amdgcn_exp2f(-(float)i0 * (13.287712379549449f / 16.0f)) * 0.15915494309189535f;
    const float r1 = pos * __builtin_amdgcn_exp2f(-(float)(i0 + 1) * (13.287712379549449f / 16.0f)) * 0.15915494309189535f;
    const float c0 = __builtin_amdgcn_cosf(r0), s0 = __builtin_amdgcn_sinf(r0), c1 = __builtin_amdgcn_cosf(r1), s1 = __builtin_amdgcn_sinf(r1);
    y0 = second ? (y0 * c0 + p0 * s0) : (y0 * c0 - p0 * s0);
    y1 = second ? (y1 * c1 + p1 * s1) : (y1 * c1 - p1 * s1);
}
__device__ __forceinline__ void phase_postproj(const Ctx& F, int l) {
    CParams& P = *F.p; unsigned char* ws = P.ws;
    bf16_t* PROJ = (bf16_t*)(ws + WS_PROJ); bf16_t* KA = (bf16_t*)(ws + WS_KA); bf16_t* VA = (bf16_t*)(ws + WS_VA); bf16_t* CKV = (bf16_t*)(ws + WS_CKV); bf16_t* KR = (bf16_t*)(ws + WS_KROPE);
    const float* qn = P.in[I_AQN] + l * 128; const float* kn = P.in[I_AKN] + l * 128; const float* mqn = P.in[I_MQN] + l * 512; const float* mkvn = P.in[I_MKVN] + l * 256;
    const int gw = F.bid * NWAVES + F.wave, NGW = F.G * NWAVES, lane = F.lane;
    for (int r = gw; r < NTOK; r += NGW) {
        const bool lat = r >= NCTX; const int lr = r - NCTX, b = lr >> 12, n = lr & 4095, prow = n >> 6, pcol = n & 63;
        const int arow = lat ? NCTX + b * KVL + n : r;
        const int cb = r >> 8, cs = r & 255;
        unsigned* P32 = (unsigned*)(PROJ + (size_t)r * NPROJ);
#pragma unroll 2
        for (int hd = 0; hd < 10; ++hd) {
            const unsigned u = P32[hd * 64 + lane]; float y0 = bf_lo(u), y1 = bf_hi(u);
            const float rs = 1.0f / sqrtf(wave_sum(y0 * y0 + y1 * y1) * (1.0f / 128.0f) + EPS);
            const float* gn = hd < 8 ? qn : kn;
            y0 *= rs * gn[2 * lane]; y1 *= rs * gn[2 * lane + 1];
            if (lat) rope128(y0, y1, lane, prow, pcol);
            if (hd < 8) P32[hd * 64 + lane] = cvt_pk_bf16(y0, y1);
            else { const int kvh = hd - 8; ((unsigned*)(KA + (size_t)arow * 256))[kvh * 64 + lane] = cvt_pk_bf16(y0, y1);
                if (!lat) *(f32x2*)(P.out + O_NAK + (((size_t)cb * 4 + l) * 256 + cs) * 256 + kvh * 128 + 2 * lane) = (f32x2){y0, y1}; }
        }
#pragma unroll
        for (int j = 0; j < 2; ++j) { const unsigned u = P32[C_AV / 2 + j * 64 + lane]; ((unsigned*)(VA + (size_t)arow * 256))[j * 64 + lane] = u;
            if (!lat) *(f32x2*)(P.out + O_NAV + (((size_t)cb * 4 + l) * 256 + cs) * 256 + j * 128 + 2 * lane) = (f32x2){bf_lo(u), bf_hi(u)}; }
#pragma unroll 2
        for (int hd = 0; hd < 8; ++hd) {
            if (!lat && hd < 4) continue;
            const unsigned u = P32[C_BQ / 2 + hd * 64 + lane]; float y0 = bf_lo(u), y1 = bf_hi(u);
            if (lat) rope128(y0, y1, lane, prow, pcol);
            if (hd >= 4) { y0 *= 0.08838834764831845f; y1 *= 0.08838834764831845f; }
            P32[C_BQ / 2 + hd * 64 + lane] = cvt_pk_bf16(y0, y1);
        }
        { u32x4 u = *(const u32x4*)(P32 + C_CQL / 2 + 4 * lane);
          float y[8] = {bf_lo(u.x), bf_hi(u.x), bf_lo(u.y), bf_hi(u.y), bf_lo(u.z), bf_hi(u.z), bf_lo(u.w), bf_hi(u.w)}; float ss = 0.f;
#pragma unroll
          for (int i = 0; i < 8; ++i) ss += y[i] * y[i];
          const float rs = 1.0f / sqrtf(wave_sum(ss) * (1.0f / 512.0f) + EPS);
          const f32x4 g0 = *(const f32x4*)(mqn + 8 * lane), g1 = *(const f32x4*)(mqn + 8 * lane + 4);
          u.x = cvt_pk_bf16(y[0] * rs * g0[0], y[1] * rs * g0[1]); u.y = cvt_pk_bf16(y[2] * rs * g0[2], y[3] * rs * g0[3]);
          u.z = cvt_pk_bf16(y[4] * rs * g1[0], y[5] * rs * g1[1]); u.w = cvt_pk_bf16(y[6] * rs * g1[2], y[7] * rs * g1[3]);
          *(u32x4*)(P32 + C_CQL / 2 + 4 * lane) = u; }
        { const u32x2 u = *(const u32x2*)(P32 + C_CKV / 2 + 2 * lane);
          float y[4] = {bf_lo(u.x), bf_hi(u.x), bf_lo(u.y), bf_hi(u.y)};
          const float rs = 1.0f / sqrtf(wave_sum((y[0] * y[0] + y[1] * y[1]) + (y[2] * y[2] + y[3] * y[3])) * (1.0f / 256.0f) + EPS);
          const f32x4 g = *(const f32x4*)(mkvn + 4 * lane);
#pragma unroll
          for (int i = 0; i < 4; ++i) y[i] *= rs * g[i];
          u32x2 w; w.x = cvt_pk_bf16(y[0], y[1]); w.y = cvt_pk_bf16(y[2], y[3]);
          *(u32x2*)(CKV + (size_t)arow * 256 + 4 * lane) = w;
          if (!lat) *(f32x4*)(P.out + O_NCKV + (((size_t)cb * 4 + l) * 256 + cs) * 256 + 4 * lane) = (f32x4){y[0], y[1], y[2], y[3]}; }
        { const unsigned u = P32[C_CKR / 2 + (lane & 31)]; float y0 = bf_lo(u), y1 = bf_hi(u);
          if (lat) rope64(y0, y1, lane & 31, prow, pcol);
          if (lane < 32) { ((unsigned*)(KR + (size_t)arow * 64))[lane] = cvt_pk_bf16(y0, y1);
              if (!lat) *(f32x2*)(P.out + O_NKR + (((size_t)cb * 4 + l) * 256 + cs) * 64 + 2 * lane) = (f32x2){y0, y1}; } }
    }
    for (int r = gw; r < 1024; r += NGW) {
        const int b = r >> 9, j = r & 511; const size_t arow = NCTX + (size_t)b * KVL + 4096 + j; const size_t src = ((size_t)b * 4 + l) * 512 + j;
        { const f32x4 k = *(const f32x4*)(P.in[I_CAK] + src * 256 + 4 * lane), v = *(const f32x4*)(P.in[I_CAV] + src * 256 + 4 * lane), c = *(const f32x4*)(P.in[I_CCKV] + src * 256 + 4 * lane);
          u32x2 w; w.x = cvt_pk_bf16(k[0], k[1]); w.y = cvt_pk_bf16(k[2], k[3]); *(u32x2*)(KA + arow * 256 + 4 * lane) = w;
          w.x = cvt_pk_bf16(v[0], v[1]); w.y = cvt_pk_bf16(v[2], v[3]); *(u32x2*)(VA + arow * 256 + 4 * lane) = w;
          w.x = cvt_pk_bf16(c[0], c[1]); w.y = cvt_pk_bf16(c[2], c[3]); *(u32x2*)(CKV + arow * 256 + 4 * lane) = w; }
        if (lane < 16) { const f32x4 k = *(const f32x4*)(P.in[I_CKR] + src * 64 + 4 * lane); u32x2 w; w.x = cvt_pk_bf16(k[0], k[1]); w.y = cvt_pk_bf16(k[2], k[3]); *(u32x2*)(KR + arow * 64 + 4 * lane) = w; }
    }
}

__device__ __forceinline__ float log_sigmoid_(float x) { return -__logf(1.0f + __expf(-x)); }
template <int SCALE_MODE>
__device__ __forceinline__ void stage_vtile(LAS char* dst, const bf16_t* src, int ld, int tid, float lg2, int jbase) {
#pragma unroll
    for (int i = 0; i < 2; ++i) { const int p = tid + 512 * i, k = p >> 4, c8 = (p & 15) * 8;
        u32x4 u = *(const u32x4*)(src + (size_t)k * ld + c8);
        if (SCALE_MODE != 0) { const float jj = (float)(jbase + k); const float f = __builtin_amdgcn_exp2f(lg2 * (SCALE_MODE == 1 ? (127.0f - jj) : jj));
            u.x = cvt_pk_bf16(bf_lo(u.x) * f, bf_hi(u.x) * f); u.y = cvt_pk_bf16(bf_lo(u.y) * f, bf_hi(u.y) * f); u.z = cvt_pk_bf16(bf_lo(u.z) * f, bf_hi(u.z) * f); u.w = cvt_pk_bf16(bf_lo(u.w) * f, bf_hi(u.w) * f); }
        *(LAS u32x4*)(dst + att::v_st(k, c8)) = u; }
}
__device__ __forceinline__ void ret_kv_unit(const Ctx& F, int l, int u) {
    CParams& P = *F.p; unsigned char* ws = P.ws;
    const int c = u >> 2, h = u & 3, row0 = c * 128, tid = F.tid, lane = F.lane, w = F.wave;
    const bf16_t* PROJ = (const bf16_t*)(ws + WS_PROJ);
    const float lgf2 = log_sigmoid_(P.in[I_RDF][l * 4 + h]) * 1.4426950408889634f, lgb2 = log_sigmoid_(P.in[I_RDB][l * 4 + h]) * 1.4426950408889634f;
    LAS char* lds = (LAS char*)F.lds;
#pragma nounroll
    for (int jt = 0; jt < 2; ++jt) {
        const bf16_t* ksrc = PROJ + (size_t)(row0 + jt * 64) * NPROJ + C_BK + h * 128;
        stage_vtile<1>(lds + jt * 16384, ksrc, NPROJ, tid, lgf2, jt * 64);
        stage_vtile<2>(lds + 32768 + jt * 16384, ksrc, NPROJ, tid, lgb2, jt * 64);
#pragma nounroll
        for (int eh = 0; eh < 2; ++eh) stage_vtile<0>(lds + 65536 + (jt * 2 + eh) * 16384, PROJ + (size_t)(row0 + jt * 64) * NPROJ + C_BV + h * 256 + eh * 128, NPROJ, tid, 0.f, 0);
    }
    __syncthreads();
    const int dblk = w & 3, eh = w >> 2;
    f32x16 accF[4] = {}, accB[4] = {};
#pragma nounroll
    for (int jt = 0; jt < 2; ++jt) {
        const int vbF = (int)(uintptr_t)lds + jt * 16384 + att::v_rd_base(lane) + dblk * 512, vbB = 32768 + vbF, vbV = 65536 + (jt * 2 + eh) * 16384 + att::v_rd_base(lane);
#define KVSTEP(KS) do { \
        const s16x4 fl = att::tr_read<att::v_rd_off(0, KS, 0)>(vbF), fh = att::tr_read<att::v_rd_off(0, KS, 1)>(vbF), bl = att::tr_read<att::v_rd_off(0, KS, 0)>(vbB), bh = att::tr_read<att::v_rd_off(0, KS, 1)>(vbB); \
        const s16x4 v0l = att::tr_read<att::v_rd_off(0, KS, 0)>(vbV), v0h = att::tr_read<att::v_rd_off(0, KS, 1)>(vbV), v1l = att::tr_read<att::v_rd_off(1, KS, 0)>(vbV), v1h = att::tr_read<att::v_rd_off(1, KS, 1)>(vbV); \
        const s16x4 v2l = att::tr_read<att::v_rd_off(2, KS, 0)>(vbV), v2h = att::tr_read<att::v_rd_off(2, KS, 1)>(vbV), v3l = att::tr_read<att::v_rd_off(3, KS, 0)>(vbV), v3h = att::tr_read<att::v_rd_off(3, KS, 1)>(vbV); \
        asm volatile("s_waitcnt lgkmcnt(0)" ::: "memory"); SBAR(); \
        const bf16x8 af = PKLH(fl, fh), ab = PKLH(bl, bh), b0 = PKLH(v0l, v0h), b1 = PKLH(v1l, v1h), b2 = PKLH(v2l, v2h), b3 = PKLH(v3l, v3h); \
        accF[0] = __builtin_amdgcn_mfma_f32_32x32x16_bf16(af, b0, accF[0], 0, 0, 0); accB[0] = __builtin_amdgcn_mfma_f32_32x32x16_bf16(ab, b0, accB[0], 0, 0, 0); \
        accF[1] = __builtin_amdgcn_mfma_f32_32x32x16_bf16(af, b1, accF[1], 0, 0, 0); accB[1] = __builtin_amdgcn_mfma_f32_32x32x16_bf16(ab, b1, accB[1], 0, 0, 0); \
        accF[2] = __builtin_amdgcn_mfma_f32_32x32x16_bf16(af, b2, accF[2], 0, 0, 0); accB[2] = __builtin_amdgcn_mfma_f32_32x32x16_bf16(ab, b2, accB[2], 0, 0, 0); \
        accF[3] = __builtin_amdgcn_mfma_f32_32x32x16_bf16(af, b3, accF[3], 0, 0, 0); accB[3] = __builtin_amdgcn_mfma_f32_32x32x16_bf16(ab, b3, accB[3], 0, 0, 0); } while (0)
        KVSTEP(0); KVSTEP(1); KVSTEP(2); KVSTEP(3);
#undef KVSTEP
    }
    float* RKV = (float*)(ws + WS_RKV) + ((size_t)(c * 4 + h) * 2) * RET_ST;
    const int r32 = lane & 31, hi = lane >> 5;
#pragma unroll
    for (int r = 0; r < 16; ++r) { const int d = dblk * 32 + att::crow(r, hi);
#pragma unroll
        for (int eb = 0; eb < 4; ++eb) { const int e = eh * 128 + eb * 32 + r32; RKV[(size_t)d * 256 + e] = accF[eb][r]; RKV[RET_ST + (size_t)d * 256 + e] = accB[eb][r]; } }
    __syncthreads();
}
__device__ __forceinline__ void phase_scan(const Ctx& F, int l) {
    CParams& P = *F.p; unsigned char* ws = P.ws;
    float* RKV = (float*)(ws + WS_RKV); bf16_t* RS = (bf16_t*)(ws + WS_RS);
    for (int it = F.bid; it < 2304; it += F.G) {
        const bool lat = it < 256; const int q = lat ? it : it - 256; const int combo = q >> 4, slab = q & 15;
        const int dir = combo & 1, h = (combo >> 1) & 3, sb = combo >> 3; const size_t e0 = (size_t)slab * 2048 + F.tid * 4;
        const float cd = __expf(128.0f * log_sigmoid_(P.in[dir ? I_RDB : I_RDF][l * 4 + h]));
        if (lat) {
            f32x4 s = *(const f32x4*)(P.in[dir ? I_SRB : I_SRF] + (((size_t)sb * 4 + l) * 4 + h) * RET_ST + e0);
            for (int t = 0; t < 32; ++t) { const int n = dir ? 31 - t : t; const size_t base = ((size_t)((32 + sb * 32 + n) * 4 + h) * 2 + dir) * RET_ST + e0;
                u32x2 w; w.x = cvt_pk_bf16(s[0], s[1]); w.y = cvt_pk_bf16(s[2], s[3]); *(u32x2*)(RS + base) = w;
                s = s * cd + *(const f32x4*)(RKV + base); }
        } else {
            f32x4 s = {0.f, 0.f, 0.f, 0.f};
#pragma unroll
            for (int t = 0; t < 2; ++t) { const int n = dir ? 1 - t : t; const size_t base = ((size_t)((sb * 2 + n) * 4 + h) * 2 + dir) * RET_ST + e0;
                u32x2 w; w.x = cvt_pk_bf16(s[0], s[1]); w.y = cvt_pk_bf16(s[2], s[3]); *(u32x2*)(RS + base) = w;
                s = s * cd + *(const f32x4*)(RKV + base); }
            *(f32x4*)(P.out + (dir ? O_NRB : O_NRF) + (((size_t)sb * 4 + l) * 4 + h) * RET_ST + e0) = s;
        }
    }
    bf16_t* CQ = (bf16_t*)(ws + WS_CQ);
    const int gw = F.bid * NWAVES + F.wave, NGW = F.G * NWAVES, lane = F.lane;
    for (int r = NCTX + gw; r < NTOK; r += NGW) {
        const int n = (r - NCTX) & 4095, prow = n >> 6, pcol = n & 63;
#pragma unroll
        for (int j = 0; j < 4; ++j) { const int hd = (lane >> 5) + 2 * j; unsigned* p = (unsigned*)(CQ + (size_t)r * 1536 + hd * 192 + 128) + (lane & 31);
            const unsigned u = *p; float y0 = bf_lo(u), y1 = bf_hi(u); rope64(y0, y1, lane & 31, prow, pcol); *p = cvt_pk_bf16(y0, y1); }
    }
}
__device__ __forceinline__ void ret_out_unit(const Ctx& F, int l, int u) {
    CParams& P = *F.p; unsigned char* ws = P.ws;
    const int c = u >> 2, h = u & 3, row0 = c * 128, tid = F.tid, lane = F.lane, w = F.wave, r32 = lane & 31, hi = lane >> 5;
    const bf16_t* PROJ = (const bf16_t*)(ws + WS_PROJ); const bf16_t* RS = (const bf16_t*)(ws + WS_RS) + ((size_t)(c * 4 + h) * 2) * RET_ST;
    const float lgf2 = log_sigmoid_(P.in[I_RDF][l * 4 + h]) * 1.4426950408889634f, lgb2 = log_sigmoid_(P.in[I_RDB][l * 4 + h]) * 1.4426950408889634f;
    LAS char* lds = (LAS char*)F.lds;
    const int qblk = w & 3, eh = w >> 2, qi = qblk * 32 + r32;
    const int ldsb = (int)(uintptr_t)lds;
    const bf16_t* Qw = PROJ + (size_t)(row0 + qi) * NPROJ + C_BQ + h * 128 + hi * 8;
#pragma nounroll
    for (int jt = 0; jt < 2; ++jt) {
        const int sr = tid >> 4, sc = (tid & 15) * 8;
        const bf16_t* ksrc = PROJ + (size_t)(row0 + jt * 64) * NPROJ + C_BK + h * 128;
        *(LAS bf16x8*)(lds + jt * 16384 + KSWZ(sr, sc * 2)) = *reinterpret_cast<const bf16x8*>(ksrc + (size_t)sr * NPROJ + sc);
        *(LAS bf16x8*)(lds + jt * 16384 + KSWZ(32 + sr, sc * 2)) = *reinterpret_cast<const bf16x8*>(ksrc + (size_t)(32 + sr) * NPROJ + sc);
#pragma nounroll
        for (int e2 = 0; e2 < 2; ++e2) stage_vtile<0>(lds + 32768 + (jt * 2 + e2) * 16384, PROJ + (size_t)(row0 + jt * 64) * NPROJ + C_BV + h * 256 + e2 * 128, NPROJ, tid, 0.f, 0);
    }
    __syncthreads();
    f32x16 o[4] = {};
    {
        bf16x8 qr[8];
#pragma unroll
        for (int d0 = 0; d0 < 8; ++d0) qr[d0] = *reinterpret_cast<const bf16x8*>(Qw + d0 * 16);
#pragma nounroll
        for (int jt = 0; jt < 2; ++jt) {
            f32x16 p0, p1; att::qkt<128>(p0, p1, lds + jt * 16384, lds, qr, r32, hi);
#pragma unroll
            for (int r = 0; r < 16; ++r) {
                const int j0 = jt * 64 + att::crow(r, hi), j1 = j0 + 32; const int d0 = qi - j0, d1 = qi - j1;
                const float w0 = d0 > 0 ? __builtin_amdgcn_exp2f(lgf2 * (float)d0) : (d0 < 0 ? __builtin_amdgcn_exp2f(lgb2 * (float)(-d0)) : 2.0f);
                const float w1 = d1 > 0 ? __builtin_amdgcn_exp2f(lgf2 * (float)d1) : (d1 < 0 ? __builtin_amdgcn_exp2f(lgb2 * (float)(-d1)) : 2.0f);
                p0[r] *= w0; p1[r] *= w1; }
            bf16x8 pa0, pa1, pa2, pa3; att::p_to_frags(p0, p1, pa0, pa1, pa2, pa3);
            att::pv_d0(o, ldsb + 32768 + (jt * 2 + eh) * 16384 + att::v_rd_base(lane), pa0, pa1, pa2, pa3);
        }
    }
    __syncthreads();
#pragma nounroll
    for (int t = 0; t < 8; ++t) stage_vtile<0>(lds + t * 16384, RS + (size_t)(t >> 2) * RET_ST + (size_t)(((t >> 1) & 1) * 64) * 256 + (t & 1) * 128, 256, tid, 0.f, 0);
    __syncthreads();
    {
        const float ff = __builtin_amdgcn_exp2f(lgf2 * (float)(qi + 1)), fb = __builtin_amdgcn_exp2f(lgb2 * (float)(128 - qi));
#pragma nounroll
        for (int sd = 0; sd < 4; ++sd) { const float f = (sd >> 1) ? fb : ff; const int dt = sd & 1; bf16x8 pa[4];
#pragma unroll
            for (int k = 0; k < 4; ++k) { const u32x4 q4 = *reinterpret_cast<const u32x4*>(Qw + (dt * 4 + k) * 16); u32x4 s4;
                s4.x = cvt_pk_bf16(bf_lo(q4.x) * f, bf_hi(q4.x) * f); s4.y = cvt_pk_bf16(bf_lo(q4.y) * f, bf_hi(q4.y) * f); s4.z = cvt_pk_bf16(bf_lo(q4.z) * f, bf_hi(q4.z) * f); s4.w = cvt_pk_bf16(bf_lo(q4.w) * f, bf_hi(q4.w) * f);
                pa[k] = *reinterpret_cast<const bf16x8*>(&s4); }
            att::pv_d0(o, ldsb + (sd * 2 + eh) * 16384 + att::v_rd_base(lane), pa[0], pa[1], pa[2], pa[3]); }
    }
    LAS float* rsum = (LAS float*)(F.lds + LDS_RS_OFF);
    float ss[16];
#pragma unroll
    for (int r = 0; r < 16; ++r) { float s = 0.f;
#pragma unroll
        for (int d0 = 0; d0 < 4; ++d0) s += o[d0][r] * o[d0][r];
        s += swz_xor<1>(s); s += swz_xor<2>(s); s += swz_xor<4>(s); s += swz_xor<8>(s); s += swz_xor<16>(s); ss[r] = s; }
    if (r32 == 0) {
#pragma unroll
        for (int r = 0; r < 16; ++r) rsum[eh * 128 + qblk * 32 + att::crow(r, hi)] = ss[r]; }
    __syncthreads();
    const float* gn = P.in[I_RGN] + l * 1024 + h * 256; bf16_t* OB = (bf16_t*)(ws + WS_OABC + SZ_O1);
#pragma unroll
    for (int r = 0; r < 16; ++r) { const int i = qblk * 32 + att::crow(r, hi);
        const float rs = 1.0f / sqrtf((rsum[i] + rsum[128 + i]) * (1.0f / 256.0f) + EPS);
#pragma unroll
        for (int d0 = 0; d0 < 4; ++d0) { const int e = eh * 128 + d0 * 32 + r32;
            const float g = __uint_as_float((unsigned)PROJ[(size_t)(row0 + i) * NPROJ + C_BG + h * 256 + e] << 16);
            OB[(size_t)(row0 + i) * 1024 + h * 256 + e] = (bf16_t)(cvt_pk_bf16(o[d0][r] * rs * gn[e] * siluf_(g), 0.f) & 0xffffu); } }
    __syncthreads();
}

constexpr int NPH_L = 11, NPH = 2 + DEPTH * NPH_L;
__global__ void __launch_bounds__(NTHR, 2) mega(Params prm) {
    extern __shared__ __attribute__((aligned(16))) unsigned char lds_raw[];
    Ctx F; F.lds = (LAS unsigned char*)lds_raw; F.tid = threadIdx.x; F.lane = F.tid & 63; F.wave = __builtin_amdgcn_readfirstlane(F.tid >> 6); F.bid = blockIdx.x; F.G = gridDim.x; F.p = (CParams*)__builtin_amdgcn_kernarg_segment_ptr();
    unsigned char* ws = F.p->ws;
    for (int u = F.tid; u < 128; u += NTHR) ((LAS unsigned*)(F.lds + LDSCTL_OFF))[u] = 0u;
    __syncthreads();
    const int lo = F.p->ph_lo, hi = F.p->ph_hi; const bool multi = (hi - lo) > 1;
    XcdBarrier bar; bar.bar = (unsigned*)(ws + WS_CTL); bar.x = 0; bar.st = nullptr;
    if (multi) bar = xcd_barrier_post((unsigned*)(ws + WS_CTL), (volatile LAS unsigned*)(F.lds + LDSCTL_OFF + 32));
#ifndef SUB_MASK
#define SUB_MASK 15
#endif
#ifndef PH_MASK
#define PH_MASK 0xFFFF
#endif
#define IN(k) (lo <= (k) && (k) < hi)
#define RELANE() do { int l_; asm volatile("v_mbcnt_lo_u32_b32 %0, -1, 0\n\tv_mbcnt_hi_u32_b32 %0, -1, %0" : "=v"(l_)); F.lane = l_; F.tid = F.wave * 64 + l_; } while (0)
#define FRESH() do { int l_; asm volatile("v_mbcnt_lo_u32_b32 %0, -1, 0\n\tv_mbcnt_hi_u32_b32 %0, -1, %0" : "=v"(l_)); F.lane = l_; F.tid = F.wave * 64 + l_; CParams* kp_ = (CParams*)__builtin_amdgcn_kernarg_segment_ptr(); asm volatile("" : "+s"(kp_)); F.p = kp_; } while (0)
#define SEAM(k) do { if (IN(k) && IN((k) + 1)) xcd_barrier(bar, F.tid == 0); } while (0)
    float* X = F.p->out;
    const float* MOD = (const float*)(ws + WS_MOD);
    bf16_t* H = (bf16_t*)(ws + WS_H); bf16_t* PROJ = (bf16_t*)(ws + WS_PROJ);
    float* PART = (float*)(ws + WS_PART);

    if ((PH_MASK & 1) && IN(0)) { FRESH(); phase_prologue(F); SEAM(0); }
    if ((PH_MASK & 2) && IN(1)) { FRESH(); norm_phase(F, F.p->in[I_XP], F.p->in[I_XS], nullptr, nullptr, X, H, nullptr, 0, nullptr, MOD, 2048, 0, F.p->in[I_GPMIX]); SEAM(1); }

    for (int l = 0; l < DEPTH; ++l) {
        const int pb = 2 + l * NPH_L; const float* MODL = MOD + (size_t)l * 3 * 12288;
        if ((PH_MASK & 4) && IN(pb + 0)) { FRESH();
            pg8::EpiBf16<0> E{PROJ, NPROJ};
            pg8::gemm_phase<pg8::EpiBf16<0>, NTOK, NPROJ, DM, DM, DM, 1, false, 0, 0>(F.lds, F.tid, H, ws + WS_WIN + l * SZ_WIN, F.G, F.bid, E);
            SEAM(pb + 0);
        }
        if ((PH_MASK & 8) && IN(pb + 1)) { FRESH(); phase_postproj(F, l); SEAM(pb + 1); }
        if ((PH_MASK & 16) && IN(pb + 2)) { FRESH();
            if (SUB_MASK & 1) { pg8::EpiBf16<0> E{(bf16_t*)(ws + WS_CQ), 1536};
              pg8::gemm_phase<pg8::EpiBf16<0>, NTOK, 1536, NPROJ, 512, 512, 1, false, 0, 0>(F.lds, F.tid, PROJ + C_CQL, ws + WS_WUQ + l * SZ_WUQ, F.G, F.bid, E); }
            if (SUB_MASK & 2) { FRESH(); pg8::EpiBf16<0> E{(bf16_t*)(ws + WS_KVUP), 2048};
              pg8::gemm_phase<pg8::EpiBf16<0>, NALL, 2048, 256, 256, 256, 1, false, 0, 0>(F.lds, F.tid, ws + WS_CKV, ws + WS_WUKV + l * SZ_WUKV, F.G, F.G - 1 - F.bid, E); }
            if (SUB_MASK & 4) { FRESH(); for (int u = F.bid; u < 384; u += F.G) { RELANE(); ret_kv_unit(F, l, u); } }
            FRESH();
            if (SUB_MASK & 8) for (int u = F.bid; u < 384; u += F.G) {
                RELANE(); int row0, kv0, seq, h;
                if (u < 256) { const int b = u >> 7; h = (u >> 4) & 7; row0 = NCTX + b * 4096 + (u & 15) * 256; kv0 = NCTX + b * KVL; seq = KVL; }
                else { const int s = (u - 256) >> 3; h = (u - 256) & 7; row0 = s * 256; kv0 = s * 256; seq = 256; }
                att::attn_body<128, NPROJ, 256, 256, 1024>(PROJ + (size_t)row0 * NPROJ + C_AQ + h * 128, (const bf16_t*)(ws + WS_KA) + (size_t)kv0 * 256 + (h >> 2) * 128, nullptr,
                    (const bf16_t*)(ws + WS_VA) + (size_t)kv0 * 256 + (h >> 2) * 128, (bf16_t*)(ws + WS_OABC) + (size_t)row0 * 1024 + h * 128, seq, (LAS char*)F.lds, F.tid);
            }
            SEAM(pb + 2);
        }
        if ((PH_MASK & 32) && IN(pb + 3)) { FRESH(); phase_scan(F, l); SEAM(pb + 3); }
        if ((PH_MASK & 64) && IN(pb + 4)) { FRESH();
            FRESH();
            if (SUB_MASK & 2) for (int u = (F.bid + F.G / 2) % F.G; u < 384; u += F.G) {
                RELANE(); int row0, kv0, seq, h;
                if (u < 256) { const int b = u >> 7; h = (u >> 4) & 7; row0 = NCTX + b * 4096 + (u & 15) * 256; kv0 = NCTX + b * KVL; seq = KVL; }
                else { const int s = (u - 256) >> 3; h = (u - 256) & 7; row0 = s * 256; kv0 = s * 256; seq = 256; }
                att::attn_simple<192, 1536, 2048, 2048, 1024>((const bf16_t*)(ws + WS_CQ) + (size_t)row0 * 1536 + h * 192, (const bf16_t*)(ws + WS_KVUP) + (size_t)kv0 * 2048 + h * 256,
                    (const bf16_t*)(ws + WS_KROPE) + (size_t)kv0 * 64, (const bf16_t*)(ws + WS_KVUP) + (size_t)kv0 * 2048 + h * 256 + 128,
                    (bf16_t*)(ws + WS_OABC + 2 * SZ_O1) + (size_t)row0 * 1024 + h * 128, seq, (LAS char*)F.lds, F.tid);
            }
            FRESH();
            if (SUB_MASK & 4) for (int u = (F.bid + F.G / 2) % F.G; u < 384; u += F.G) { RELANE(); ret_out_unit(F, l, u); }
            SEAM(pb + 4);
        }
        if ((PH_MASK & 128) && IN(pb + 5)) { FRESH();
            pg8::EpiBranch E{PROJ + C_GATE, NPROJ, PART, (bf16_t*)(ws + WS_MERGED)};
            pg8::gemm_phase<pg8::EpiBranch, NTOK, DM, 1024, 1024, 1024, 3, true, SZ_O1, SZ_WBR1>(F.lds, F.tid, ws + WS_OABC, ws + WS_WBR + (size_t)l * 3 * SZ_WBR1, F.G, F.bid, E);
            SEAM(pb + 5);
        }
        if ((PH_MASK & 256) && IN(pb + 6)) { FRESH();
            pg8::EpiF32Z E{PART, DM, (size_t)NTOK * DM};
            pg8::gemm_phase<pg8::EpiF32Z, NTOK, DM, DM, DM, 1024, 2, false, 2048, 2048>(F.lds, F.tid, ws + WS_MERGED, ws + WS_WOUT + l * SZ_WOUT, F.G, F.bid, E);
            SEAM(pb + 6);
        }
        if ((PH_MASK & 512) && IN(pb + 7)) { FRESH();
            norm_phase(F, X, X + (size_t)NCTX * DM, PART, PART + (size_t)NTOK * DM, X, H, MODL, 4096, F.p->in[I_GPOMIX] + l * DM, MODL, 8192, 6144, F.p->in[I_GPMLP] + l * DM);
            SEAM(pb + 7);
        }
        if ((PH_MASK & 1024) && IN(pb + 8)) { FRESH();
            pg8::EpiBf16<1> E{PROJ, DFF};
            pg8::gemm_phase<pg8::EpiBf16<1>, NTOK, DFF, DM, DM, DM, 1, false, 0, 0>(F.lds, F.tid, H, ws + WS_WUP + l * SZ_WUP, F.G, F.bid, E);
            SEAM(pb + 8);
        }
        if ((PH_MASK & 2048) && IN(pb + 9)) { FRESH();
            pg8::EpiF32Z E{PART, DM, (size_t)NTOK * DM};
            pg8::gemm_phase<pg8::EpiF32Z, NTOK, DM, DFF, DFF, 4096, 2, false, 8192, 8192>(F.lds, F.tid, PROJ, ws + WS_WDN + l * SZ_WUP, F.G, F.bid, E);
            SEAM(pb + 9);
        }
        if ((PH_MASK & 4096) && IN(pb + 10)) { FRESH();
            const bool more = (l + 1 < DEPTH);
            norm_phase(F, X, X + (size_t)NCTX * DM, PART, PART + (size_t)NTOK * DM, X, H, MODL, 10240, F.p->in[I_GPOMLP] + l * DM,
                       MODL + 3 * 12288, 2048, 0, more ? F.p->in[I_GPMIX] + (l + 1) * DM : nullptr);
            SEAM(pb + 10);
        }
    }
#undef IN
#undef SEAM
}

#ifndef MK_MULTI
#define MK_MULTI 0
#endif
extern "C" void kernel_launch(void* const* d_in, const int* in_sizes, int n_in, void* d_out, int out_size, void* d_ws, size_t ws_size, hipStream_t stream) {
    static int grid = 0;
    if (grid == 0) {
        if (n_in != 32 || out_size != (int)O_END || ws_size < WS_END) { fprintf(stderr, "kernel_launch: unexpected shapes: n_in %d out %d ws %zu (need %zu)\n", n_in, out_size, ws_size, (size_t)WS_END); grid = -1; return; }
        int dev = 0, cus = 0, per_cu = 0;
        if (hipGetDevice(&dev) != hipSuccess || hipDeviceGetAttribute(&cus, hipDeviceAttributeMultiprocessorCount, dev) != hipSuccess) { grid = -1; return; }
        if (hipFuncSetAttribute((const void*)mega, hipFuncAttributeMaxDynamicSharedMemorySize, LDS_BYTES) != hipSuccess) { fprintf(stderr, "kernel_launch: hipFuncSetAttribute failed\n"); grid = -1; return; }
        if (hipOccupancyMaxActiveBlocksPerMultiprocessor(&per_cu, (const void*)mega, NTHR, LDS_BYTES) != hipSuccess || per_cu < 1) fprintf(stderr, "kernel_launch: occupancy query says %d\n", per_cu);
        (void)hipGetLastError();
        grid = cus;
    }
    if (grid < 0) return;
    (void)hipMemsetAsync((char*)d_ws + WS_CTL, 0, CTL_BYTES, stream);
    Params p{};
    for (int i = 0; i < 32; ++i) p.in[i] = (const float*)d_in[i];
    p.out = (float*)d_out; p.ws = (unsigned char*)d_ws;
#if MK_MULTI
    for (int k = 0; k < NPH; ++k) { p.ph_lo = k; p.ph_hi = k + 1; hipLaunchKernelGGL(mega, dim3(grid), dim3(NTHR), LDS_BYTES, stream, p); }
#else
    p.ph_lo = 0; p.ph_hi = NPH;
    hipLaunchKernelGGL(mega, dim3(grid), dim3(NTHR), LDS_BYTES, stream, p);
#endif
    const hipError_t le = hipPeekAtLastError();
    if (le != hipSuccess) fprintf(stderr, "kernel_launch: launch failed: %s\n", hipGetErrorName(le));
}
```

Measured before the change: 10.47 ms.

## Store split-K partials in bf16, prefetch postproj rows, hoist rope tables, add phase-duplication probe

The out-projection and MLP-down split-K GEMMs now write their two partial sums as bf16 instead of fp32. The norm phase reads and adds these bf16 partials, which halves the traffic for those intermediates but loses some precision in the residual update. The post-projection phase now prefetches the next row's values into registers, batches the per-head wave reductions, and hoists the rope cos/sin and norm-weight loads. A DUP_MASK debug mechanism is also added to repeat phases for timing; it is off by default.

Measured after the change: 9.962 ms. -4.9%, faster.

```diff
diff --git a/kernel.hip b/kernel.hip
--- a/kernel.hip
+++ b/kernel.hip
@@ -157,13 +157,13 @@
 
 template <int ACT  > struct EpiBf16 {
     static constexpr bool PERM = true;
-    bf16_t* O; int ldc;
+    bf16_t* O; int ldc; size_t zstride;
     __device__ __forceinline__ void operator()(const f32x4 (&acc)[2][2][4][2], const Unit& u, int wr, int wc, int fr, int fq) const {
-        const int row0 = u.pm * BM + wr * 64 + fr; const int col0 = u.pn * BM + wc * 32 + 8 * fq;
+        const int row0 = u.pm * BM + wr * 64 + fr; const int col0 = u.pn * BM + wc * 32 + 8 * fq; bf16_t* Oz = O + (size_t)u.z * zstride;
 #pragma unroll
         for (int ai = 0; ai < 2; ++ai)
 #pragma unroll
-            for (int m = 0; m < 4; ++m) { bf16_t* rowp = O + (size_t)(row0 + ai * HALF + m * 16) * ldc + col0;
+            for (int m = 0; m < 4; ++m) { bf16_t* rowp = Oz + (size_t)(row0 + ai * HALF + m * 16) * ldc + col0;
 #pragma unroll
                 for (int bj = 0; bj < 2; ++bj) { f32x4 v0 = acc[ai][bj][m][0], v1 = acc[ai][bj][m][1];
                     if (ACT == 1) {
@@ -583,7 +583,7 @@
     }
 }
 
-__device__ __forceinline__ void norm_phase(const Ctx& F, const float* xin_ctx, const float* xin_lat, const float* o0, const float* o1, float* X, bf16_t* H,
+__device__ __forceinline__ void norm_phase(const Ctx& F, const float* xin_ctx, const float* xin_lat, const bf16_t* o0, const bf16_t* o1, float* X, bf16_t* H,
                                            const float* modA, int gate_off, const float* gA, const float* modB, int scale_off, int shift_off, const float* gB) {
     const int gw = F.bid * NWAVES + F.wave, NGW = F.G * NWAVES;
     for (int r = gw; r < NTOK; r += NGW) {
@@ -595,7 +595,8 @@
         if (o0) {
             f32x4 o[8]; float ss = 0.f;
 #pragma unroll
-            for (int j = 0; j < 8; ++j) { o[j] = *(const f32x4*)(o0 + (size_t)r * DM + (F.lane + 64 * j) * 4) + *(const f32x4*)(o1 + (size_t)r * DM + (F.lane + 64 * j) * 4);
+            for (int j = 0; j < 8; ++j) { const u32x2 pa = *(const u32x2*)(o0 + (size_t)r * DM + (F.lane + 64 * j) * 4), pb = *(const u32x2*)(o1 + (size_t)r * DM + (F.lane + 64 * j) * 4);
+                o[j] = (f32x4){bf_lo(pa.x) + bf_lo(pb.x), bf_hi(pa.x) + bf_hi(pb.x), bf_lo(pa.y) + bf_lo(pb.y), bf_hi(pa.y) + bf_hi(pb.y)};
                 ss += (o[j][0] * o[j][0] + o[j][1] * o[j][1]) + (o[j][2] * o[j][2] + o[j][3] * o[j][3]); }
             const float rs = 1.0f / sqrtf(wave_sum(ss) * (1.0f / DM) + EPS);
 #pragma unroll
@@ -619,78 +620,98 @@
     }
 }
 
-__device__ __forceinline__ void rope128(float& y0, float& y1, int lane, int prow, int pcol) {
-    const float p0 = swz_xor<16>(y0), p1 = swz_xor<16>(y1);
-    const int within = (2 * lane) & 63, i0 = within & 31; const bool second = (lane & 16) != 0; const float pos = (float)((lane >> 5) ? pcol : prow);
+struct RopeCS { float c0, s0, c1, s1; };
+__device__ __forceinline__ RopeCS rope_cs128(int lane, int prow, int pcol) {
+    const int i0 = (2 * lane) & 31; const float pos = (float)((lane >> 5) ? pcol : prow);
     const float r0 = pos * __builtin_amdgcn_exp2f(-(float)i0 * (13.287712379549449f / 32.0f)) * 0.15915494309189535f;
     const float r1 = pos * __builtin_amdgcn_exp2f(-(float)(i0 + 1) * (13.287712379549449f / 32.0f)) * 0.15915494309189535f;
-    const float c0 = __builtin_amdgcn_cosf(r0), s0 = __builtin_amdgcn_sinf(r0), c1 = __builtin_amdgcn_cosf(r1), s1 = __builtin_amdgcn_sinf(r1);
-    y0 = second ? (y0 * c0 + p0 * s0) : (y0 * c0 - p0 * s0);
-    y1 = second ? (y1 * c1 + p1 * s1) : (y1 * c1 - p1 * s1);
-}
-__device__ __forceinline__ void rope64(float& y0, float& y1, int g, int prow, int pcol) {
-    const float p0 = swz_xor<8>(y0), p1 = swz_xor<8>(y1);
-    const int within = (2 * g) & 31, i0 = within & 15; const bool second = (g & 8) != 0; const float pos = (float)((g >> 4) ? pcol : prow);
+    RopeCS t; t.c0 = __builtin_amdgcn_cosf(r0); t.s0 = __builtin_amdgcn_sinf(r0); t.c1 = __builtin_amdgcn_cosf(r1); t.s1 = __builtin_amdgcn_sinf(r1);
+    if ((lane & 16) == 0) { t.s0 = -t.s0; t.s1 = -t.s1; }
+    return t;
+}
+__device__ __forceinline__ RopeCS rope_cs64(int g, int prow, int pcol) {
+    const int i0 = (2 * g) & 15; const float pos = (float)((g >> 4) ? pcol : prow);
     const float r0 = pos * __builtin_amdgcn_exp2f(-(float)i0 * (13.287712379549449f / 16.0f)) * 0.15915494309189535f;
     const float r1 = pos * __builtin_amdgcn_exp2f(-(float)(i0 + 1) * (13.287712379549449f / 16.0f)) * 0.15915494309189535f;
-    const float c0 = __builtin_amdgcn_cosf(r0), s0 = __builtin_amdgcn_sinf(r0), c1 = __builtin_amdgcn_cosf(r1), s1 = __builtin_amdgcn_sinf(r1);
-    y0 = second ? (y0 * c0 + p0 * s0) : (y0 * c0 - p0 * s0);
-    y1 = second ? (y1 * c1 + p1 * s1) : (y1 * c1 - p1 * s1);
-}
+    RopeCS t; t.c0 = __builtin_amdgcn_cosf(r0); t.s0 = __builtin_amdgcn_sinf(r0); t.c1 = __builtin_amdgcn_cosf(r1); t.s1 = __builtin_amdgcn_sinf(r1);
+    if ((g & 8) == 0) { t.s0 = -t.s0; t.s1 = -t.s1; }
+    return t;
+}
+__device__ __forceinline__ void rope128(float& y0, float& y1, const RopeCS& t) { const float p0 = swz_xor<16>(y0), p1 = swz_xor<16>(y1); y0 = y0 * t.c0 + p0 * t.s0; y1 = y1 * t.c1 + p1 * t.s1; }
+__device__ __forceinline__ void rope64(float& y0, float& y1, const RopeCS& t) { const float p0 = swz_xor<8>(y0), p1 = swz_xor<8>(y1); y0 = y0 * t.c0 + p0 * t.s0; y1 = y1 * t.c1 + p1 * t.s1; }
+struct PPRow { unsigned uq[10], uv[2], ub[8], ukr; u32x4 ucq; u32x2 ukv; };
+__device__ __forceinline__ void pp_load(PPRow& R, const unsigned* P32, int lane) {
+#pragma unroll
+    for (int hd = 0; hd < 10; ++hd) R.uq[hd] = P32[hd * 64 + lane];
+#pragma unroll
+    for (int j = 0; j < 2; ++j) R.uv[j] = P32[C_AV / 2 + j * 64 + lane];
+#pragma unroll
+    for (int hd = 0; hd < 8; ++hd) R.ub[hd] = P32[C_BQ / 2 + hd * 64 + lane];
+    R.ucq = *(const u32x4*)(P32 + C_CQL / 2 + 4 * lane); R.ukv = *(const u32x2*)(P32 + C_CKV / 2 + 2 * lane); R.ukr = P32[C_CKR / 2 + (lane & 31)];
+}
+template <bool DRY>
 __device__ __forceinline__ void phase_postproj(const Ctx& F, int l) {
     CParams& P = *F.p; unsigned char* ws = P.ws;
     bf16_t* PROJ = (bf16_t*)(ws + WS_PROJ); bf16_t* KA = (bf16_t*)(ws + WS_KA); bf16_t* VA = (bf16_t*)(ws + WS_VA); bf16_t* CKV = (bf16_t*)(ws + WS_CKV); bf16_t* KR = (bf16_t*)(ws + WS_KROPE);
-    const float* qn = P.in[I_AQN] + l * 128; const float* kn = P.in[I_AKN] + l * 128; const float* mqn = P.in[I_MQN] + l * 512; const float* mkvn = P.in[I_MKVN] + l * 256;
     const int gw = F.bid * NWAVES + F.wave, NGW = F.G * NWAVES, lane = F.lane;
+    const f32x2 qn = *(const f32x2*)(P.in[I_AQN] + l * 128 + 2 * lane), kn = *(const f32x2*)(P.in[I_AKN] + l * 128 + 2 * lane);
+    const f32x4 mq0 = *(const f32x4*)(P.in[I_MQN] + l * 512 + 8 * lane), mq1 = *(const f32x4*)(P.in[I_MQN] + l * 512 + 8 * lane + 4), mkv = *(const f32x4*)(P.in[I_MKVN] + l * 256 + 4 * lane);
+    PPRow cur, nxt;
+    if (gw < NTOK) pp_load(cur, (const unsigned*)(PROJ + (size_t)gw * NPROJ), lane);
     for (int r = gw; r < NTOK; r += NGW) {
+        if (r + NGW < NTOK) pp_load(nxt, (const unsigned*)(PROJ + (size_t)(r + NGW) * NPROJ), lane);
         const bool lat = r >= NCTX; const int lr = r - NCTX, b = lr >> 12, n = lr & 4095, prow = n >> 6, pcol = n & 63;
         const int arow = lat ? NCTX + b * KVL + n : r;
         const int cb = r >> 8, cs = r & 255;
-        unsigned* P32 = (unsigned*)(PROJ + (size_t)r * NPROJ);
-#pragma unroll 2
+        unsigned* P32 = DRY ? (unsigned*)((bf16_t*)(ws + WS_PART) + (size_t)r * 5632) : (unsigned*)(PROJ + (size_t)r * NPROJ);
+        RopeCS t128, t64;
+        if (lat) { t128 = rope_cs128(lane, prow, pcol); t64 = rope_cs64(lane & 31, prow, pcol); }
+        float y0[10], y1[10], ss[10];
+#pragma unroll
+        for (int hd = 0; hd < 10; ++hd) { y0[hd] = bf_lo(cur.uq[hd]); y1[hd] = bf_hi(cur.uq[hd]); ss[hd] = y0[hd] * y0[hd] + y1[hd] * y1[hd]; }
+#pragma unroll
+        for (int hd = 0; hd < 10; ++hd) ss[hd] = wave_sum(ss[hd]);
+#pragma unroll
         for (int hd = 0; hd < 10; ++hd) {
-            const unsigned u = P32[hd * 64 + lane]; float y0 = bf_lo(u), y1 = bf_hi(u);
-            const float rs = 1.0f / sqrtf(wave_sum(y0 * y0 + y1 * y1) * (1.0f / 128.0f) + EPS);
-            const float* gn = hd < 8 ? qn : kn;
-            y0 *= rs * gn[2 * lane]; y1 *= rs * gn[2 * lane + 1];
-            if (lat) rope128(y0, y1, lane, prow, pcol);
-            if (hd < 8) P32[hd * 64 + lane] = cvt_pk_bf16(y0, y1);
-            else { const int kvh = hd - 8; ((unsigned*)(KA + (size_t)arow * 256))[kvh * 64 + lane] = cvt_pk_bf16(y0, y1);
-                if (!lat) *(f32x2*)(P.out + O_NAK + (((size_t)cb * 4 + l) * 256 + cs) * 256 + kvh * 128 + 2 * lane) = (f32x2){y0, y1}; }
-        }
-#pragma unroll
-        for (int j = 0; j < 2; ++j) { const unsigned u = P32[C_AV / 2 + j * 64 + lane]; ((unsigned*)(VA + (size_t)arow * 256))[j * 64 + lane] = u;
+            const float rs = 1.0f / sqrtf(ss[hd] * (1.0f / 128.0f) + EPS); const f32x2 gn = hd < 8 ? qn : kn;
+            float a0 = y0[hd] * rs * gn[0], a1 = y1[hd] * rs * gn[1];
+            if (lat) rope128(a0, a1, t128);
+            if (hd < 8) P32[hd * 64 + lane] = cvt_pk_bf16(a0, a1);
+            else { const int kvh = hd - 8; ((unsigned*)(KA + (size_t)arow * 256))[kvh * 64 + lane] = cvt_pk_bf16(a0, a1);
+                if (!lat) *(f32x2*)(P.out + O_NAK + (((size_t)cb * 4 + l) * 256 + cs) * 256 + kvh * 128 + 2 * lane) = (f32x2){a0, a1}; }
+        }
+#pragma unroll
+        for (int j = 0; j < 2; ++j) { const unsigned u = cur.uv[j]; ((unsigned*)(VA + (size_t)arow * 256))[j * 64 + lane] = u;
             if (!lat) *(f32x2*)(P.out + O_NAV + (((size_t)cb * 4 + l) * 256 + cs) * 256 + j * 128 + 2 * lane) = (f32x2){bf_lo(u), bf_hi(u)}; }
-#pragma unroll 2
+#pragma unroll
         for (int hd = 0; hd < 8; ++hd) {
             if (!lat && hd < 4) continue;
-            const unsigned u = P32[C_BQ / 2 + hd * 64 + lane]; float y0 = bf_lo(u), y1 = bf_hi(u);
-            if (lat) rope128(y0, y1, lane, prow, pcol);
-            if (hd >= 4) { y0 *= 0.08838834764831845f; y1 *= 0.08838834764831845f; }
-            P32[C_BQ / 2 + hd * 64 + lane] = cvt_pk_bf16(y0, y1);
-        }
-        { u32x4 u = *(const u32x4*)(P32 + C_CQL / 2 + 4 * lane);
-          float y[8] = {bf_lo(u.x), bf_hi(u.x), bf_lo(u.y), bf_hi(u.y), bf_lo(u.z), bf_hi(u.z), bf_lo(u.w), bf_hi(u.w)}; float ss = 0.f;
-#pragma unroll
-          for (int i = 0; i < 8; ++i) ss += y[i] * y[i];
-          const float rs = 1.0f / sqrtf(wave_sum(ss) * (1.0f / 512.0f) + EPS);
-          const f32x4 g0 = *(const f32x4*)(mqn + 8 * lane), g1 = *(const f32x4*)(mqn + 8 * lane + 4);
-          u.x = cvt_pk_bf16(y[0] * rs * g0[0], y[1] * rs * g0[1]); u.y = cvt_pk_bf16(y[2] * rs * g0[2], y[3] * rs * g0[3]);
-          u.z = cvt_pk_bf16(y[4] * rs * g1[0], y[5] * rs * g1[1]); u.w = cvt_pk_bf16(y[6] * rs * g1[2], y[7] * rs * g1[3]);
+            float a0 = bf_lo(cur.ub[hd]), a1 = bf_hi(cur.ub[hd]);
+            if (lat) rope128(a0, a1, t128);
+            if (hd >= 4) { a0 *= 0.08838834764831845f; a1 *= 0.08838834764831845f; }
+            P32[C_BQ / 2 + hd * 64 + lane] = cvt_pk_bf16(a0, a1);
+        }
+        { u32x4 u = cur.ucq;
+          float y[8] = {bf_lo(u.x), bf_hi(u.x), bf_lo(u.y), bf_hi(u.y), bf_lo(u.z), bf_hi(u.z), bf_lo(u.w), bf_hi(u.w)}; float s2 = 0.f;
+#pragma unroll
+          for (int i = 0; i < 8; ++i) s2 += y[i] * y[i];
+          const float rs = 1.0f / sqrtf(wave_sum(s2) * (1.0f / 512.0f) + EPS);
+          u.x = cvt_pk_bf16(y[0] * rs * mq0[0], y[1] * rs * mq0[1]); u.y = cvt_pk_bf16(y[2] * rs * mq0[2], y[3] * rs * mq0[3]);
+          u.z = cvt_pk_bf16(y[4] * rs * mq1[0], y[5] * rs * mq1[1]); u.w = cvt_pk_bf16(y[6] * rs * mq1[2], y[7] * rs * mq1[3]);
           *(u32x4*)(P32 + C_CQL / 2 + 4 * lane) = u; }
-        { const u32x2 u = *(const u32x2*)(P32 + C_CKV / 2 + 2 * lane);
+        { const u32x2 u = cur.ukv;
           float y[4] = {bf_lo(u.x), bf_hi(u.x), bf_lo(u.y), bf_hi(u.y)};
           const float rs = 1.0f / sqrtf(wave_sum((y[0] * y[0] + y[1] * y[1]) + (y[2] * y[2] + y[3] * y[3])) * (1.0f / 256.0f) + EPS);
-          const f32x4 g = *(const f32x4*)(mkvn + 4 * lane);
-#pragma unroll
-          for (int i = 0; i < 4; ++i) y[i] *= rs * g[i];
+#pragma unroll
+          for (int i = 0; i < 4; ++i) y[i] *= rs * mkv[i];
           u32x2 w; w.x = cvt_pk_bf16(y[0], y[1]); w.y = cvt_pk_bf16(y[2], y[3]);
           *(u32x2*)(CKV + (size_t)arow * 256 + 4 * lane) = w;
           if (!lat) *(f32x4*)(P.out + O_NCKV + (((size_t)cb * 4 + l) * 256 + cs) * 256 + 4 * lane) = (f32x4){y[0], y[1], y[2], y[3]}; }
-        { const unsigned u = P32[C_CKR / 2 + (lane & 31)]; float y0 = bf_lo(u), y1 = bf_hi(u);
-          if (lat) rope64(y0, y1, lane & 31, prow, pcol);
-          if (lane < 32) { ((unsigned*)(KR + (size_t)arow * 64))[lane] = cvt_pk_bf16(y0, y1);
-              if (!lat) *(f32x2*)(P.out + O_NKR + (((size_t)cb * 4 + l) * 256 + cs) * 64 + 2 * lane) = (f32x2){y0, y1}; } }
+        { float a0 = bf_lo(cur.ukr), a1 = bf_hi(cur.ukr);
+          if (lat) rope64(a0, a1, t64);
+          if (lane < 32) { ((unsigned*)(KR + (size_t)arow * 64))[lane] = cvt_pk_bf16(a0, a1);
+              if (!lat) *(f32x2*)(P.out + O_NKR + (((size_t)cb * 4 + l) * 256 + cs) * 64 + 2 * lane) = (f32x2){a0, a1}; } }
+        cur = nxt;
     }
     for (int r = gw; r < 1024; r += NGW) {
         const int b = r >> 9, j = r & 511; const size_t arow = NCTX + (size_t)b * KVL + 4096 + j; const size_t src = ((size_t)b * 4 + l) * 512 + j;
@@ -753,7 +774,7 @@
         for (int eb = 0; eb < 4; ++eb) { const int e = eh * 128 + eb * 32 + r32; RKV[(size_t)d * 256 + e] = accF[eb][r]; RKV[RET_ST + (size_t)d * 256 + e] = accB[eb][r]; } }
     __syncthreads();
 }
-__device__ __forceinline__ void phase_scan(const Ctx& F, int l) {
+__device__ __forceinline__ void phase_scan(const Ctx& F, int l, bool do_rope) {
     CParams& P = *F.p; unsigned char* ws = P.ws;
     float* RKV = (float*)(ws + WS_RKV); bf16_t* RS = (bf16_t*)(ws + WS_RS);
     for (int it = F.bid; it < 2304; it += F.G) {
@@ -776,11 +797,13 @@
     }
     bf16_t* CQ = (bf16_t*)(ws + WS_CQ);
     const int gw = F.bid * NWAVES + F.wave, NGW = F.G * NWAVES, lane = F.lane;
-    for (int r = NCTX + gw; r < NTOK; r += NGW) {
-        const int n = (r - NCTX) & 4095, prow = n >> 6, pcol = n & 63;
-#pragma unroll
-        for (int j = 0; j < 4; ++j) { const int hd = (lane >> 5) + 2 * j; unsigned* p = (unsigned*)(CQ + (size_t)r * 1536 + hd * 192 + 128) + (lane & 31);
-            const unsigned u = *p; float y0 = bf_lo(u), y1 = bf_hi(u); rope64(y0, y1, lane & 31, prow, pcol); *p = cvt_pk_bf16(y0, y1); }
+    if (do_rope) for (int r = NCTX + gw; r < NTOK; r += NGW) {
+        const int n = (r - NCTX) & 4095, prow = n >> 6, pcol = n & 63; const RopeCS t64 = rope_cs64(lane & 31, prow, pcol);
+        unsigned uu[4];
+#pragma unroll
+        for (int j = 0; j < 4; ++j) uu[j] = *((const unsigned*)(CQ + (size_t)r * 1536 + ((lane >> 5) + 2 * j) * 192 + 128) + (lane & 31));
+#pragma unroll
+        for (int j = 0; j < 4; ++j) { float y0 = bf_lo(uu[j]), y1 = bf_hi(uu[j]); rope64(y0, y1, t64); *((unsigned*)(CQ + (size_t)r * 1536 + ((lane >> 5) + 2 * j) * 192 + 128) + (lane & 31)) = cvt_pk_bf16(y0, y1); }
     }
 }
 __device__ __forceinline__ void ret_out_unit(const Ctx& F, int l, int u) {
@@ -872,6 +895,10 @@
 #ifndef PH_MASK
 #define PH_MASK 0xFFFF
 #endif
+#ifndef DUP_MASK
+#define DUP_MASK 0
+#endif
+#define REPS(bit) ((DUP_MASK & (bit)) ? 2 : 1)
 #define IN(k) (lo <= (k) && (k) < hi)
 #define RELANE() do { int l_; asm volatile("v_mbcnt_lo_u32_b32 %0, -1, 0\n\tv_mbcnt_hi_u32_b32 %0, -1, %0" : "=v"(l_)); F.lane = l_; F.tid = F.wave * 64 + l_; } while (0)
 #define FRESH() do { int l_; asm volatile("v_mbcnt_lo_u32_b32 %0, -1, 0\n\tv_mbcnt_hi_u32_b32 %0, -1, %0" : "=v"(l_)); F.lane = l_; F.tid = F.wave * 64 + l_; CParams* kp_ = (CParams*)__builtin_amdgcn_kernarg_segment_ptr(); asm volatile("" : "+s"(kp_)); F.p = kp_; } while (0)
@@ -881,21 +908,21 @@
     bf16_t* H = (bf16_t*)(ws + WS_H); bf16_t* PROJ = (bf16_t*)(ws + WS_PROJ);
     float* PART = (float*)(ws + WS_PART);
 
-    if ((PH_MASK & 1) && IN(0)) { FRESH(); phase_prologue(F); SEAM(0); }
+    if ((PH_MASK & 1) && IN(0)) _Pragma("nounroll") for (int rp = 0; rp < REPS(1); ++rp) { FRESH(); phase_prologue(F); SEAM(0); }
     if ((PH_MASK & 2) && IN(1)) { FRESH(); norm_phase(F, F.p->in[I_XP], F.p->in[I_XS], nullptr, nullptr, X, H, nullptr, 0, nullptr, MOD, 2048, 0, F.p->in[I_GPMIX]); SEAM(1); }
 
     for (int l = 0; l < DEPTH; ++l) {
         const int pb = 2 + l * NPH_L; const float* MODL = MOD + (size_t)l * 3 * 12288;
-        if ((PH_MASK & 4) && IN(pb + 0)) { FRESH();
-            pg8::EpiBf16<0> E{PROJ, NPROJ};
+        if ((PH_MASK & 4) && IN(pb + 0)) _Pragma("nounroll") for (int rp = 0; rp < REPS(4); ++rp) { FRESH();
+            pg8::EpiBf16<0> E{PROJ, NPROJ, 0};
             pg8::gemm_phase<pg8::EpiBf16<0>, NTOK, NPROJ, DM, DM, DM, 1, false, 0, 0>(F.lds, F.tid, H, ws + WS_WIN + l * SZ_WIN, F.G, F.bid, E);
             SEAM(pb + 0);
         }
-        if ((PH_MASK & 8) && IN(pb + 1)) { FRESH(); phase_postproj(F, l); SEAM(pb + 1); }
-        if ((PH_MASK & 16) && IN(pb + 2)) { FRESH();
-            if (SUB_MASK & 1) { pg8::EpiBf16<0> E{(bf16_t*)(ws + WS_CQ), 1536};
+        if ((PH_MASK & 8) && IN(pb + 1)) _Pragma("nounroll") for (int rp = 0; rp < REPS(8); ++rp) { FRESH(); if (REPS(8) == 2 && rp == 0) phase_postproj<true>(F, l); else phase_postproj<false>(F, l); SEAM(pb + 1); }
+        if ((PH_MASK & 16) && IN(pb + 2)) _Pragma("nounroll") for (int rp = 0; rp < REPS(16); ++rp) { FRESH();
+            if (SUB_MASK & 1) { pg8::EpiBf16<0> E{(bf16_t*)(ws + WS_CQ), 1536, 0};
               pg8::gemm_phase<pg8::EpiBf16<0>, NTOK, 1536, NPROJ, 512, 512, 1, false, 0, 0>(F.lds, F.tid, PROJ + C_CQL, ws + WS_WUQ + l * SZ_WUQ, F.G, F.bid, E); }
-            if (SUB_MASK & 2) { FRESH(); pg8::EpiBf16<0> E{(bf16_t*)(ws + WS_KVUP), 2048};
+            if (SUB_MASK & 2) { FRESH(); pg8::EpiBf16<0> E{(bf16_t*)(ws + WS_KVUP), 2048, 0};
               pg8::gemm_phase<pg8::EpiBf16<0>, NALL, 2048, 256, 256, 256, 1, false, 0, 0>(F.lds, F.tid, ws + WS_CKV, ws + WS_WUKV + l * SZ_WUKV, F.G, F.G - 1 - F.bid, E); }
             if (SUB_MASK & 4) { FRESH(); for (int u = F.bid; u < 384; u += F.G) { RELANE(); ret_kv_unit(F, l, u); } }
             FRESH();
@@ -908,8 +935,8 @@
             }
             SEAM(pb + 2);
         }
-        if ((PH_MASK & 32) && IN(pb + 3)) { FRESH(); phase_scan(F, l); SEAM(pb + 3); }
-        if ((PH_MASK & 64) && IN(pb + 4)) { FRESH();
+        if ((PH_MASK & 32) && IN(pb + 3)) _Pragma("nounroll") for (int rp = 0; rp < REPS(32); ++rp) { FRESH(); phase_scan(F, l, rp == 0); SEAM(pb + 3); }
+        if ((PH_MASK & 64) && IN(pb + 4)) _Pragma("nounroll") for (int rp = 0; rp < REPS(64); ++rp) { FRESH();
             FRESH();
             if (SUB_MASK & 2) for (int u = (F.bid + F.G / 2) % F.G; u < 384; u += F.G) {
                 RELANE(); int row0, kv0, seq, h;
@@ -923,33 +950,33 @@
             if (SUB_MASK & 4) for (int u = (F.bid + F.G / 2) % F.G; u < 384; u += F.G) { RELANE(); ret_out_unit(F, l, u); }
             SEAM(pb + 4);
         }
-        if ((PH_MASK & 128) && IN(pb + 5)) { FRESH();
+        if ((PH_MASK & 128) && IN(pb + 5)) _Pragma("nounroll") for (int rp = 0; rp < REPS(128); ++rp) { FRESH();
             pg8::EpiBranch E{PROJ + C_GATE, NPROJ, PART, (bf16_t*)(ws + WS_MERGED)};
             pg8::gemm_phase<pg8::EpiBranch, NTOK, DM, 1024, 1024, 1024, 3, true, SZ_O1, SZ_WBR1>(F.lds, F.tid, ws + WS_OABC, ws + WS_WBR + (size_t)l * 3 * SZ_WBR1, F.G, F.bid, E);
             SEAM(pb + 5);
         }
-        if ((PH_MASK & 256) && IN(pb + 6)) { FRESH();
-            pg8::EpiF32Z E{PART, DM, (size_t)NTOK * DM};
-            pg8::gemm_phase<pg8::EpiF32Z, NTOK, DM, DM, DM, 1024, 2, false, 2048, 2048>(F.lds, F.tid, ws + WS_MERGED, ws + WS_WOUT + l * SZ_WOUT, F.G, F.bid, E);
+        if ((PH_MASK & 256) && IN(pb + 6)) _Pragma("nounroll") for (int rp = 0; rp < REPS(256); ++rp) { FRESH();
+            pg8::EpiBf16<0> E{(bf16_t*)PART, DM, (size_t)NTOK * DM};
+            pg8::gemm_phase<pg8::EpiBf16<0>, NTOK, DM, DM, DM, 1024, 2, false, 2048, 2048>(F.lds, F.tid, ws + WS_MERGED, ws + WS_WOUT + l * SZ_WOUT, F.G, F.bid, E);
             SEAM(pb + 6);
         }
-        if ((PH_MASK & 512) && IN(pb + 7)) { FRESH();
-            norm_phase(F, X, X + (size_t)NCTX * DM, PART, PART + (size_t)NTOK * DM, X, H, MODL, 4096, F.p->in[I_GPOMIX] + l * DM, MODL, 8192, 6144, F.p->in[I_GPMLP] + l * DM);
+        if ((PH_MASK & 512) && IN(pb + 7)) _Pragma("nounroll") for (int rp = 0; rp < REPS(512); ++rp) { FRESH();
+            norm_phase(F, X, X + (size_t)NCTX * DM, (const bf16_t*)PART, (const bf16_t*)PART + (size_t)NTOK * DM, (REPS(512) == 2 && rp == 0) ? (float*)PROJ : X, (REPS(512) == 2 && rp == 0) ? (bf16_t*)(ws + WS_PROJ + SZ_PART1) : H, MODL, 4096, F.p->in[I_GPOMIX] + l * DM, MODL, 8192, 6144, F.p->in[I_GPMLP] + l * DM);
             SEAM(pb + 7);
         }
-        if ((PH_MASK & 1024) && IN(pb + 8)) { FRESH();
-            pg8::EpiBf16<1> E{PROJ, DFF};
+        if ((PH_MASK & 1024) && IN(pb + 8)) _Pragma("nounroll") for (int rp = 0; rp < REPS(1024); ++rp) { FRESH();
+            pg8::EpiBf16<1> E{PROJ, DFF, 0};
             pg8::gemm_phase<pg8::EpiBf16<1>, NTOK, DFF, DM, DM, DM, 1, false, 0, 0>(F.lds, F.tid, H, ws + WS_WUP + l * SZ_WUP, F.G, F.bid, E);
             SEAM(pb + 8);
         }
-        if ((PH_MASK & 2048) && IN(pb + 9)) { FRESH();
-            pg8::EpiF32Z E{PART, DM, (size_t)NTOK * DM};
-            pg8::gemm_phase<pg8::EpiF32Z, NTOK, DM, DFF, DFF, 4096, 2, false, 8192, 8192>(F.lds, F.tid, PROJ, ws + WS_WDN + l * SZ_WUP, F.G, F.bid, E);
+        if ((PH_MASK & 2048) && IN(pb + 9)) _Pragma("nounroll") for (int rp = 0; rp < REPS(2048); ++rp) { FRESH();
+            pg8::EpiBf16<0> E{(bf16_t*)PART, DM, (size_t)NTOK * DM};
+            pg8::gemm_phase<pg8::EpiBf16<0>, NTOK, DM, DFF, DFF, 4096, 2, false, 8192, 8192>(F.lds, F.tid, PROJ, ws + WS_WDN + l * SZ_WUP, F.G, F.bid, E);
             SEAM(pb + 9);
         }
-        if ((PH_MASK & 4096) && IN(pb + 10)) { FRESH();
+        if ((PH_MASK & 4096) && IN(pb + 10)) _Pragma("nounroll") for (int rp = 0; rp < REPS(4096); ++rp) { FRESH();
             const bool more = (l + 1 < DEPTH);
-            norm_phase(F, X, X + (size_t)NCTX * DM, PART, PART + (size_t)NTOK * DM, X, H, MODL, 10240, F.p->in[I_GPOMLP] + l * DM,
+            norm_phase(F, X, X + (size_t)NCTX * DM, (const bf16_t*)PART, (const bf16_t*)PART + (size_t)NTOK * DM, (REPS(4096) == 2 && rp == 0) ? (float*)PROJ : X, (REPS(4096) == 2 && rp == 0) ? (bf16_t*)(ws + WS_PROJ + SZ_PART1) : H, MODL, 10240, F.p->in[I_GPOMLP] + l * DM,
                        MODL + 3 * 12288, 2048, 0, more ? F.p->in[I_GPMIX] + (l + 1) * DM : nullptr);
             SEAM(pb + 10);
         }
```
